# Optimization experiments

Measured on AMD Instinct MI355X. Metric: run time of the kernel, lower is better.

## Reference

```python
"""Two layers of a hybrid decoder trunk with parallel head groups (Hymba-style).

Each layer computes, with sandwich RMSNorm around both sub-layers:
  h   = RMSNorm_pre(x)
  p   = h @ W_in   (one combined projection; columns partitioned among 4 mixers)
  m   = concat[GLA(p_A), DiffAttn(p_B), S5(p_C), RG-LRU(p_D)] @ W_out
  x   = x + RMSNorm_post(m)
  x   = x + RMSNorm_post2(sqrelu_mlp(RMSNorm_pre2(x)))
All mixers are causal. Input x: (BATCH, SEQ, D_MODEL); output: (BATCH, SEQ, D_MODEL).
"""
import math
import jax, jax.numpy as jnp
from jax import lax
import numpy as np

D_MODEL = 1024
BATCH = 8
SEQ = 4096
DEPTH = 2

GROUP_WIDTH = D_MODEL // 4
D_MIX = 4 * GROUP_WIDTH
EPS = 1e-6

GLA_HEADS = 4
GLA_DK = GROUP_WIDTH // (2 * GLA_HEADS)
GLA_DV = GROUP_WIDTH // GLA_HEADS
GLA_GATE_RANK = 16
GLA_GATE_NORM = 16.0
GLA_CHUNK = 64

DIFF_HEADS = 4
DIFF_DH = GROUP_WIDTH // (2 * DIFF_HEADS)
DIFF_DV = 2 * DIFF_DH
DIFF_BLOCK = 128
ROPE_THETA = 10000.0

S5_CH = 16
S5_GROUPS = GROUP_WIDTH // S5_CH
S5_STATE = 64

LRU_WIDTH = GROUP_WIDTH
LRU_BLOCKS = 4
LRU_BLOCK = LRU_WIDTH // LRU_BLOCKS
LRU_CONV = 4
LRU_C = 8.0

D_FF = 4 * D_MODEL

SPLITS = (GLA_HEADS * GLA_DK, GLA_HEADS * GLA_DK, GLA_HEADS * GLA_DV, GLA_GATE_RANK, GLA_HEADS * GLA_DV,
          DIFF_HEADS * 2 * DIFF_DH, DIFF_HEADS * 2 * DIFF_DH, DIFF_HEADS * DIFF_DV,
          GROUP_WIDTH,
          LRU_WIDTH, LRU_WIDTH)
D_IN = sum(SPLITS)


def _rmsnorm(x, g):
    xf = x.astype(jnp.float32)
    y = xf * lax.rsqrt(jnp.mean(xf * xf, axis=-1, keepdims=True) + EPS) * g.astype(jnp.float32)
    return y.astype(x.dtype)


def _split_cols(p):
    offs = [int(o) for o in np.cumsum(SPLITS)[:-1]]
    return jnp.split(p, offs, axis=-1)


def _lin_combine(e1, e2):
    a1, b1 = e1
    a2, b2 = e2
    return (a2 * a1, a2 * b1 + b2)


def _gla(q, k, v, glr, og, w_gate, b_gate, norm_g):
    """Chunked GLA. q,k: (B,S,H*DK); v,og: (B,S,H*DV); glr: (B,S,rank). -> (B,S,H*DV)"""
    f32 = jnp.float32
    B, S, _ = q.shape
    H, DK, DV, C = GLA_HEADS, GLA_DK, GLA_DV, GLA_CHUNK
    NC = S // C

    def chunks(t, d):
        return t.astype(f32).reshape(B, NC, C, H, d).transpose(0, 3, 1, 2, 4)

    qc = chunks(q, DK) * (DK ** -0.5)
    kc = chunks(k, DK)
    vc = chunks(v, DV)
    g = jax.nn.log_sigmoid(glr.astype(f32) @ w_gate.astype(f32) + b_gate.astype(f32)) / GLA_GATE_NORM
    gc = g.reshape(B, NC, C, H, DK).transpose(0, 3, 1, 2, 4)
    bcum = jnp.cumsum(gc, axis=3)
    blast = bcum[:, :, :, -1:, :]
    q_dec = qc * jnp.exp(bcum)
    k_dec = kc * jnp.exp(-bcum)
    k_st = kc * jnp.exp(blast - bcum)
    mask = jnp.tril(jnp.ones((C, C), dtype=bool))
    attn = jnp.where(mask, jnp.einsum('bhncd,bhnjd->bhncj', q_dec, k_dec), 0.0)
    o = jnp.einsum('bhncj,bhnjv->bhncv', attn, vc)
    kv = jnp.einsum('bhncd,bhncv->bhndv', k_st, vc)
    dec = jnp.exp(blast[:, :, :, 0, :])

    def step(state, inp):
        d, kvn = inp
        return d[..., None] * state + kvn, state

    _, s_prev = lax.scan(step, jnp.zeros((B, H, DK, DV), f32),
                         (jnp.moveaxis(dec, 2, 0), jnp.moveaxis(kv, 2, 0)))
    s_prev = jnp.moveaxis(s_prev, 0, 2)
    o = o + jnp.einsum('bhncd,bhndv->bhncv', q_dec, s_prev)
    o = o.transpose(0, 2, 3, 1, 4).reshape(B, S, H, DV)
    o = _rmsnorm(o, norm_g) * jax.nn.silu(og.astype(f32).reshape(B, S, H, DV))
    return o.reshape(B, S, H * DV)


def _rope_tables(S, dh):
    inv = ROPE_THETA ** (-jnp.arange(0, dh, 2, dtype=jnp.float32) / dh)
    ang = jnp.arange(S, dtype=jnp.float32)[:, None] * inv[None, :]
    emb = jnp.concatenate([ang, ang], axis=-1)
    return jnp.cos(emb), jnp.sin(emb)


def _rope(x, cos, sin):
    c = cos[None, :, None, None, :].astype(x.dtype)
    s = sin[None, :, None, None, :].astype(x.dtype)
    x1, x2 = jnp.split(x, 2, axis=-1)
    return x * c + jnp.concatenate([-x2, x1], axis=-1) * s


def _diff_attn(q, k, v, lq1, lk1, lq2, lk2, norm_g, lam_init):
    """Causal differential attention, 128-query block sweep. -> (B,S,H*DV)"""
    f32 = jnp.float32
    B, S, _ = q.shape
    H, DH, DV, BLK = DIFF_HEADS, DIFF_DH, DIFF_DV, DIFF_BLOCK
    NB = S // BLK
    cos, sin = _rope_tables(S, DH)
    q = _rope(q.reshape(B, S, H, 2, DH), cos, sin) * (DH ** -0.5)
    k = _rope(k.reshape(B, S, H, 2, DH), cos, sin)
    v = v.reshape(B, S, H, DV)
    lam = (jnp.exp(jnp.sum(lq1.astype(f32) * lk1.astype(f32)))
           - jnp.exp(jnp.sum(lq2.astype(f32) * lk2.astype(f32))) + lam_init)
    qb = q.reshape(B, NB, BLK, H, 2, DH).transpose(1, 0, 2, 3, 4, 5)
    kpos = jnp.arange(S)

    def block(args):
        q_blk, i = args
        s = jnp.einsum('bqhcd,bkhcd->bhcqk', q_blk, k).astype(f32)
        qpos = i * BLK + jnp.arange(BLK)
        mask = kpos[None, :] <= qpos[:, None]
        p = jax.nn.softmax(jnp.where(mask, s, -jnp.inf), axis=-1)
        w = p[:, :, 0] - lam * p[:, :, 1]
        return jnp.einsum('bhqk,bkhv->bqhv', w.astype(v.dtype), v)

    o = lax.map(block, (qb, jnp.arange(NB)))
    o = o.transpose(1, 0, 2, 3, 4).reshape(B, S, H, DV)
    o = _rmsnorm(o, norm_g) * (1.0 - lam_init)
    return o.reshape(B, S, H * DV)


def _s5(u, log_step, a_re, a_im, b_re, b_im, c_re, c_im, d, w_glu, b_glu):
    """S5: groups of 16 channels drive one 64-dim complex diagonal state (ZOH). -> (B,S,W)"""
    f32 = jnp.float32
    B, S, W = u.shape
    G, P, CH = S5_GROUPS, S5_STATE, S5_CH
    uf = u.astype(f32)
    ug = uf.reshape(B, S, G, CH)
    step = jnp.exp(log_step.astype(f32))[:, None]
    lr, li = a_re.astype(f32), a_im.astype(f32)
    mag = jnp.exp(lr * step)
    ab_re = mag * jnp.cos(li * step)
    ab_im = mag * jnp.sin(li * step)
    den = lr * lr + li * li
    nr, ni = ab_re - 1.0, ab_im
    cr = (nr * lr + ni * li) / den
    ci = (ni * lr - nr * li) / den
    br, bi = b_re.astype(f32), b_im.astype(f32)
    bb_re = cr[..., None] * br - ci[..., None] * bi
    bb_im = cr[..., None] * bi + ci[..., None] * br
    bu_re = jnp.einsum('bsgh,gph->bsgp', ug, bb_re)
    bu_im = jnp.einsum('bsgh,gph->bsgp', ug, bb_im)
    ar = jnp.broadcast_to(ab_re[None, None], (1, S, G, P))
    ai = jnp.broadcast_to(ab_im[None, None], (1, S, G, P))

    def combine(e1, e2):
        a1r, a1i, b1r, b1i = e1
        a2r, a2i, b2r, b2i = e2
        return (a2r * a1r - a2i * a1i, a2r * a1i + a2i * a1r,
                a2r * b1r - a2i * b1i + b2r, a2r * b1i + a2i * b1r + b2i)

    _, _, xr, xi = lax.associative_scan(combine, (ar, ai, bu_re, bu_im), axis=1)
    y = (jnp.einsum('gqp,bsgp->bsgq', c_re.astype(f32), xr)
         - jnp.einsum('gqp,bsgp->bsgq', c_im.astype(f32), xi))
    y = y.reshape(B, S, W) + d.astype(f32) * uf
    y = jax.nn.gelu(y)
    return y * jax.nn.sigmoid(y @ w_glu.astype(f32) + b_glu.astype(f32))


def _rglru(xb, gate, conv_w, conv_b, w_a, b_a, w_x, b_x, lam):
    """Griffin recurrent block: conv4 -> RG-LRU, times GeLU gate branch. -> (B,S,W)"""
    f32 = jnp.float32
    B, S, W = xb.shape
    xc = lax.conv_general_dilated(xb.astype(f32), conv_w.astype(f32)[:, None, :],
                                  window_strides=(1,), padding=[(LRU_CONV - 1, 0)],
                                  dimension_numbers=('NWC', 'WIO', 'NWC'),
                                  feature_group_count=W) + conv_b.astype(f32)
    xr = xc.reshape(B, S, LRU_BLOCKS, LRU_BLOCK)
    r = jax.nn.sigmoid(jnp.einsum('bsnc,ncd->bsnd', xr, w_a.astype(f32)).reshape(B, S, W) + b_a.astype(f32))
    i = jax.nn.sigmoid(jnp.einsum('bsnc,ncd->bsnd', xr, w_x.astype(f32)).reshape(B, S, W) + b_x.astype(f32))
    log_a = -LRU_C * r * jax.nn.softplus(-lam.astype(f32))
    a = jnp.exp(log_a)
    mult = jnp.sqrt(jnp.maximum(-jnp.expm1(2.0 * log_a), 1e-12))
    _, h = lax.associative_scan(_lin_combine, (a, mult * (i * xc)), axis=1)
    return h * jax.nn.gelu(gate.astype(f32))


def setup_inputs(seed: int = 0) -> dict:
    key = jax.random.key(seed)
    ks = iter(jax.random.split(key, 48))
    f32 = jnp.float32
    L = DEPTH

    def nrm(shape, scale):
        return jax.random.normal(next(ks), shape, f32) * scale

    def gain(shape):
        return 1.0 + 0.01 * jax.random.normal(next(ks), shape, f32)

    x = nrm((BATCH, SEQ, D_MODEL), 1.0)
    ln_mix_pre = gain((L, D_MODEL))
    ln_mix_post = gain((L, D_MODEL))
    ln_ffn_pre = gain((L, D_MODEL))
    ln_ffn_post = gain((L, D_MODEL))
    w_in = nrm((L, D_MODEL, D_IN), D_MODEL ** -0.5)
    w_out = nrm((L, D_MIX, D_MODEL), D_MIX ** -0.5)
    gla_w_gate = nrm((L, GLA_GATE_RANK, GLA_HEADS * GLA_DK), GLA_GATE_RANK ** -0.5)
    gla_b_gate = nrm((L, GLA_HEADS * GLA_DK), 0.01)
    gla_norm = gain((L, GLA_DV))
    diff_lq1 = nrm((L, DIFF_DH), 0.1)
    diff_lk1 = nrm((L, DIFF_DH), 0.1)
    diff_lq2 = nrm((L, DIFF_DH), 0.1)
    diff_lk2 = nrm((L, DIFF_DH), 0.1)
    diff_norm = gain((L, DIFF_DV))
    s5_log_step = jax.random.uniform(next(ks), (L, S5_GROUPS), f32,
                                     minval=math.log(1e-3), maxval=math.log(1e-1))
    s5_a_re = -0.5 + nrm((L, S5_GROUPS, S5_STATE), 0.01)
    s5_a_im = math.pi * jnp.arange(S5_STATE, dtype=f32)[None, None, :] + nrm((L, S5_GROUPS, S5_STATE), 0.01)
    s5_b_re = nrm((L, S5_GROUPS, S5_STATE, S5_CH), (2 * S5_CH) ** -0.5)
    s5_b_im = nrm((L, S5_GROUPS, S5_STATE, S5_CH), (2 * S5_CH) ** -0.5)
    s5_c_re = nrm((L, S5_GROUPS, S5_CH, S5_STATE), (2 * S5_STATE) ** -0.5)
    s5_c_im = nrm((L, S5_GROUPS, S5_CH, S5_STATE), (2 * S5_STATE) ** -0.5)
    s5_d = nrm((L, GROUP_WIDTH), 1.0)
    s5_w_glu = nrm((L, GROUP_WIDTH, GROUP_WIDTH), GROUP_WIDTH ** -0.5)
    s5_b_glu = nrm((L, GROUP_WIDTH), 0.01)
    lru_conv_w = nrm((L, LRU_CONV, LRU_WIDTH), LRU_CONV ** -0.5)
    lru_conv_b = nrm((L, LRU_WIDTH), 0.01)
    lru_w_a = nrm((L, LRU_BLOCKS, LRU_BLOCK, LRU_BLOCK), LRU_BLOCK ** -0.5)
    lru_b_a = nrm((L, LRU_WIDTH), 0.01)
    lru_w_x = nrm((L, LRU_BLOCKS, LRU_BLOCK, LRU_BLOCK), LRU_BLOCK ** -0.5)
    lru_b_x = nrm((L, LRU_WIDTH), 0.01)
    a_pow = jax.random.uniform(next(ks), (L, LRU_WIDTH), f32, minval=0.9, maxval=0.999)
    a0 = a_pow ** (1.0 / LRU_C)
    lru_lambda = jnp.log(a0) - jnp.log1p(-a0)
    ffn_w1 = nrm((L, D_MODEL, D_FF), D_MODEL ** -0.5)
    ffn_w2 = nrm((L, D_FF, D_MODEL), D_FF ** -0.5)
    return {"x": x, "ln_mix_pre": ln_mix_pre, "ln_mix_post": ln_mix_post,
            "ln_ffn_pre": ln_ffn_pre, "ln_ffn_post": ln_ffn_post,
            "w_in": w_in, "w_out": w_out,
            "gla_w_gate": gla_w_gate, "gla_b_gate": gla_b_gate, "gla_norm": gla_norm,
            "diff_lq1": diff_lq1, "diff_lk1": diff_lk1, "diff_lq2": diff_lq2, "diff_lk2": diff_lk2,
            "diff_norm": diff_norm,
            "s5_log_step": s5_log_step, "s5_a_re": s5_a_re, "s5_a_im": s5_a_im,
            "s5_b_re": s5_b_re, "s5_b_im": s5_b_im, "s5_c_re": s5_c_re, "s5_c_im": s5_c_im,
            "s5_d": s5_d, "s5_w_glu": s5_w_glu, "s5_b_glu": s5_b_glu,
            "lru_conv_w": lru_conv_w, "lru_conv_b": lru_conv_b, "lru_w_a": lru_w_a, "lru_b_a": lru_b_a,
            "lru_w_x": lru_w_x, "lru_b_x": lru_b_x, "lru_lambda": lru_lambda,
            "ffn_w1": ffn_w1, "ffn_w2": ffn_w2}


def reference(x, ln_mix_pre, ln_mix_post, ln_ffn_pre, ln_ffn_post, w_in, w_out,
              gla_w_gate, gla_b_gate, gla_norm,
              diff_lq1, diff_lk1, diff_lq2, diff_lk2, diff_norm,
              s5_log_step, s5_a_re, s5_a_im, s5_b_re, s5_b_im, s5_c_re, s5_c_im,
              s5_d, s5_w_glu, s5_b_glu,
              lru_conv_w, lru_conv_b, lru_w_a, lru_b_a, lru_w_x, lru_b_x, lru_lambda,
              ffn_w1, ffn_w2):
    for l in range(DEPTH):
        lam_init = 0.8 - 0.6 * math.exp(-0.3 * l)
        h = _rmsnorm(x, ln_mix_pre[l])
        proj = h @ w_in[l]
        (g_q, g_k, g_v, g_lr, g_og, d_q, d_k, d_v, s_u, r_x, r_g) = _split_cols(proj)
        o_a = _gla(g_q, g_k, g_v, g_lr, g_og, gla_w_gate[l], gla_b_gate[l], gla_norm[l])
        o_b = _diff_attn(d_q, d_k, d_v, diff_lq1[l], diff_lk1[l], diff_lq2[l], diff_lk2[l],
                         diff_norm[l], lam_init)
        o_c = _s5(s_u, s5_log_step[l], s5_a_re[l], s5_a_im[l], s5_b_re[l], s5_b_im[l],
                  s5_c_re[l], s5_c_im[l], s5_d[l], s5_w_glu[l], s5_b_glu[l])
        o_d = _rglru(r_x, r_g, lru_conv_w[l], lru_conv_b[l], lru_w_a[l], lru_b_a[l],
                     lru_w_x[l], lru_b_x[l], lru_lambda[l])
        mix = jnp.concatenate([o_a.astype(x.dtype), o_b.astype(x.dtype),
                               o_c.astype(x.dtype), o_d.astype(x.dtype)], axis=-1) @ w_out[l]
        x = x + _rmsnorm(mix, ln_mix_post[l])
        h = _rmsnorm(x, ln_ffn_pre[l])
        f = jnp.square(jax.nn.relu(h @ ffn_w1[l])) @ ffn_w2[l]
        x = x + _rmsnorm(f, ln_ffn_post[l])
    return x
```

## Files before the change

kernel.hip:

```cpp
#include <hip/hip_runtime.h>
#include <hip/hip_cooperative_groups.h>
#include <cstdio>
#include <cstdint>
namespace cg = cooperative_groups;
#define DUP_MASK 0
namespace pg8 {
#define PG8_LAS __attribute__((address_space(3)))
typedef unsigned short bf16_t;
typedef short bf16x8 __attribute__((ext_vector_type(8)));
typedef float f32x4 __attribute__((ext_vector_type(4)));
typedef unsigned u32x4 __attribute__((ext_vector_type(4)));
constexpr int BM = 256, BK = 64, HALF = 128, HTB = HALF * BK * 2  , STAGE_BYTES = 8 * HTB, NXCD = 8, WGM = 8;

__host__ __device__ __forceinline__ int lds_byte(int r, int c) { const int st = (r >> 4) * 2 + (c >> 5), rr = r & 15, cc = c & 31, ob = rr * 64 + cc * 2; return st * 1024 + (ob ^ (((ob >> 9) & 1) << 5)); }
__host__ __device__ __forceinline__ void stage_rc(int b, int& R, int& C) { const int st = b / 1024, sb = b % 1024, swz = sb ^ (((sb >> 9) & 1) << 5); R = (st >> 1) * 16 + swz / 64; C = (st & 1) * 32 + (swz % 64) / 2; }
__host__ __device__ __forceinline__ int perm32(int rho) { const int n = rho >> 4, i = rho & 15; return 8 * (i >> 2) + 4 * n + (i & 3); }

struct Unit { int pm, pn; };
struct Gemm { const bf16_t* A; const bf16_t* Bt; int M, N, K; };

struct StaticOrder {
    int nM, nN, nwg, G, c;
    __host__ __device__ void init(int M, int N, int G_, int c_) { nM = M / BM; nN = N / BM; nwg = nM * nN; G = G_; c = c_; }
    __host__ __device__ bool next(int i, Unit& u) const {
        const long L = (long)i * G + c; if (L >= nwg) return false;
        int wgid = (int)L; { const int q = nwg / NXCD, r = nwg % NXCD, xcd = wgid % NXCD, off = wgid / NXCD; wgid = (xcd < r ? xcd * (q + 1) : r * (q + 1) + (xcd - r) * q) + off; }
        const int nig = WGM * nN, gid = wgid / nig, fm = gid * WGM, gsz = (nM - fm) < WGM ? (nM - fm) : WGM;
        u.pm = fm + ((wgid % nig) % gsz); u.pn = (wgid % nig) / gsz; return true;
    }
    __device__ __forceinline__ void a_ready(const Unit&) const {}
    __device__ __forceinline__ void done(const Unit&) const {}
};

__device__ __forceinline__ unsigned cvt_pk_bf16(float lo, float hi) { unsigned r; asm volatile("v_cvt_pk_bf16_f32 %0, %1, %2" : "=v"(r) : "v"(lo), "v"(hi)); return r; }
template <int ACT> struct EpiBf16 {
    static constexpr bool PERM = true, AFTER_DRAIN = false;
    bf16_t* O; int ldc;
    __device__ __forceinline__ void operator()(const f32x4 (&acc)[2][2][4][2], const Unit& u, int wr, int wc, int fr, int fq) const {
        const int row0 = u.pm * BM + wr * 64 + fr; const int col0 = u.pn * BM + wc * 32 + 8 * fq;
#pragma unroll
        for (int ai = 0; ai < 2; ++ai)
#pragma unroll
            for (int m = 0; m < 4; ++m) { bf16_t* rowp = O + (size_t)(row0 + ai * HALF + m * 16) * ldc + col0;
#pragma unroll
                for (int bj = 0; bj < 2; ++bj) { f32x4 v0 = acc[ai][bj][m][0], v1 = acc[ai][bj][m][1];
                    if (ACT == 2) {
#pragma unroll
                        for (int e = 0; e < 4; ++e) { float a = v0[e] > 0.f ? v0[e] : 0.f; v0[e] = a * a; float b = v1[e] > 0.f ? v1[e] : 0.f; v1[e] = b * b; } }
                    u32x4 w; w.x = cvt_pk_bf16(v0[0], v0[1]); w.y = cvt_pk_bf16(v0[2], v0[3]); w.z = cvt_pk_bf16(v1[0], v1[1]); w.w = cvt_pk_bf16(v1[2], v1[3]);
                    *(u32x4*)(rowp + bj * HALF) = w; } }
    }
    __device__ __forceinline__ void fused(f32x4 (&)[2][2][4][2], const Unit&, int, int, int, int, PG8_LAS unsigned char*, int, int) const {}
};
struct EpiGlu {
    static constexpr bool PERM = true, AFTER_DRAIN = false;
    const bf16_t* Y_; const float* bias_; bf16_t* O; int ldo, coff;
    __device__ __forceinline__ void operator()(const f32x4 (&acc)[2][2][4][2], const Unit& u, int wr, int wc, int fr, int fq) const {
        const int row0 = u.pm * BM + wr * 64 + fr; const int col0 = u.pn * BM + wc * 32 + 8 * fq;
        const float* bias = bias_; const bf16_t* Y = Y_; asm volatile("" : "+s"(bias), "+s"(Y));
#pragma unroll
        for (int ai = 0; ai < 2; ++ai)
#pragma unroll
            for (int m = 0; m < 4; ++m) { const size_t row = (size_t)(row0 + ai * HALF + m * 16);
#pragma unroll
                for (int bj = 0; bj < 2; ++bj) { const int c = col0 + bj * HALF;
                    const f32x4 v0 = acc[ai][bj][m][0], v1 = acc[ai][bj][m][1];
                    const f32x4 b0 = *(const f32x4*)(bias + c), b1 = *(const f32x4*)(bias + c + 4);
                    const u32x4 yv = *(const u32x4*)(Y + row * 256 + c);
                    float y[8], o[8];
                    y[0] = __uint_as_float(yv.x << 16); y[1] = __uint_as_float(yv.x & 0xffff0000u); y[2] = __uint_as_float(yv.y << 16); y[3] = __uint_as_float(yv.y & 0xffff0000u);
                    y[4] = __uint_as_float(yv.z << 16); y[5] = __uint_as_float(yv.z & 0xffff0000u); y[6] = __uint_as_float(yv.w << 16); y[7] = __uint_as_float(yv.w & 0xffff0000u);
#pragma unroll
                    for (int e = 0; e < 4; ++e) { o[e] = y[e] * __builtin_amdgcn_rcpf(1.f + __expf(-(v0[e] + b0[e]))); o[4 + e] = y[4 + e] * __builtin_amdgcn_rcpf(1.f + __expf(-(v1[e] + b1[e]))); }
                    u32x4 w; w.x = cvt_pk_bf16(o[0], o[1]); w.y = cvt_pk_bf16(o[2], o[3]); w.z = cvt_pk_bf16(o[4], o[5]); w.w = cvt_pk_bf16(o[6], o[7]);
                    *(u32x4*)(O + row * ldo + coff + c) = w; }
                asm volatile("" ::: "memory"); }
    }
    __device__ __forceinline__ void fused(f32x4 (&)[2][2][4][2], const Unit&, int, int, int, int, PG8_LAS unsigned char*, int, int) const {}
};
template <class Epi, class Sched, bool ALIGN_EPI = false, bool SP2 = false>
__device__ __forceinline__ void gemm_phase(PG8_LAS unsigned char* lds, const Gemm g, const Sched& S, const Epi& E) {
    int tid_l = threadIdx.x; asm volatile("" : "+v"(tid_l));
    const int tid = tid_l, wid = __builtin_amdgcn_readfirstlane(tid >> 6), lane = tid & 63, wr = wid >> 2, wc = wid & 3, fr = lane & 15, fq = lane >> 4;
    const int K = g.K, nt = K / BK;
    unsigned voffA[2], voffB[2];
#pragma unroll
    for (int i = 0; i < 2; ++i) { int R, C; stage_rc(tid * 16 + i * 8192, R, C); const int Rb = Epi::PERM ? ((R & ~31) + perm32(R & 31)) : R;
        voffA[i] = (unsigned)(R * K + C) * 2u; voffB[i] = (unsigned)(Rb * K + C) * 2u; }
    const size_t kstep = (size_t)(BK * 2);
    const size_t hstep = (size_t)HALF * K * 2;
    const size_t tstep = 2 * hstep;
    const unsigned ldsw = (unsigned)wid * 1024u;
    const int aoff = lds_byte(wr * 64 + fr, fq * 8), boff = lds_byte(wc * 32 + fr, fq * 8);
#define PG8_SA(b, h) (((b) * 2 + (h)) * HTB)
#define PG8_SB(b, h) ((4 + (b) * 2 + (h)) * HTB)
#define PG8_STAGE(bufoff, gbase, voff) do { _Pragma("unroll") for (int _i = 0; _i < 2; ++_i) \
        __builtin_amdgcn_global_load_lds((const unsigned*)((const char*)(gbase) + (voff)[_i]), (PG8_LAS unsigned*)(lds + (bufoff) + ldsw + _i * 8192), 16, 0, 0); } while (0)
#define PG8_LDA(dst, b, h) do { _Pragma("unroll") for (int m = 0; m < 4; ++m) _Pragma("unroll") for (int k = 0; k < 2; ++k) dst[m][k] = *(const PG8_LAS bf16x8*)(lds + PG8_SA(b, h) + aoff + m * 2048 + k * 1024); } while (0)
#define PG8_LDB(dst, b, h) do { _Pragma("unroll") for (int n = 0; n < 2; ++n) _Pragma("unroll") for (int k = 0; k < 2; ++k) dst[n][k] = *(const PG8_LAS bf16x8*)(lds + PG8_SB(b, h) + boff + n * 2048 + k * 1024); } while (0)
#define PG8_MMA(ai, bj, At, Bt) do { __builtin_amdgcn_s_setprio(1); _Pragma("unroll") for (int m = 0; m < 4; ++m) _Pragma("unroll") for (int n = 0; n < 2; ++n) _Pragma("unroll") for (int k = 0; k < 2; ++k) \
        acc[ai][bj][m][n] = __builtin_amdgcn_mfma_f32_16x16x32_bf16(Bt[n][k], At[m][k], acc[ai][bj][m][n], 0, 0, 0); __builtin_amdgcn_s_setprio(0); } while (0)
#define PG8_WAIT_V(n) asm volatile("s_waitcnt vmcnt(" #n ")" ::: "memory")
#define PG8_WAIT_L(n) asm volatile("s_waitcnt lgkmcnt(" #n ")" ::: "memory")
#define PG8_BAR __builtin_amdgcn_s_barrier()
#define PG8_SCHED __builtin_amdgcn_sched_barrier(0)
    Unit cur, nxt; int ui = 0;
    if (!S.next(0, cur)) return;
    f32x4 acc[2][2][4][2];
#pragma unroll
    for (int a = 0; a < 2; ++a)
#pragma unroll
        for (int b = 0; b < 2; ++b)
#pragma unroll
            for (int m = 0; m < 4; ++m)
#pragma unroll
                for (int n = 0; n < 2; ++n) acc[a][b][m][n] = (f32x4){0.f, 0.f, 0.f, 0.f};
    bf16x8 At[4][2], B0[2][2], B1[2][2];
    const char* cA = (const char*)g.A + (size_t)cur.pm * tstep; const char* cB = (const char*)g.Bt + (size_t)cur.pn * tstep;
    S.a_ready(cur);
    if constexpr (SP2) {
        PG8_STAGE(PG8_SB(0, 0), cB, voffB); PG8_STAGE(PG8_SB(0, 1), cB + hstep, voffB); PG8_STAGE(PG8_SA(0, 0), cA, voffA); PG8_STAGE(PG8_SA(0, 1), cA + hstep, voffA);
        if (wr == 1) PG8_BAR;
        PG8_WAIT_V(2); PG8_BAR;
        PG8_STAGE(PG8_SB(1, 0), cB + kstep, voffB); PG8_STAGE(PG8_SA(1, 0), cA + kstep, voffA); PG8_STAGE(PG8_SB(1, 1), cB + hstep + kstep, voffB);
        PG8_WAIT_V(6); PG8_BAR;
    } else {
        PG8_STAGE(PG8_SB(0, 0), cB, voffB); PG8_STAGE(PG8_SA(0, 0), cA, voffA); PG8_STAGE(PG8_SB(0, 1), cB + hstep, voffB); PG8_STAGE(PG8_SA(0, 1), cA + hstep, voffA);
        if (wr == 1) PG8_BAR;
        PG8_WAIT_V(4); PG8_BAR;
        PG8_STAGE(PG8_SB(1, 0), cB + kstep, voffB); PG8_STAGE(PG8_SA(1, 0), cA + kstep, voffA); PG8_STAGE(PG8_SB(1, 1), cB + hstep + kstep, voffB);
        PG8_WAIT_V(6); PG8_BAR;
    }
    for (;;) {
        const bool has_next = S.next(ui + 1, nxt);
        const char* nA = has_next ? (const char*)g.A + (size_t)nxt.pm * tstep : cA; const char* nB = has_next ? (const char*)g.Bt + (size_t)nxt.pn * tstep : cB;
        for (int t = 0; t < nt; t += 2) {
            const bool last = (t == nt - 2);
            const char* a1 = cA + (size_t)(t + 1) * kstep;
            const char* a2 = last ? nA : cA + (size_t)(t + 2) * kstep; const char* b2 = last ? nB : cB + (size_t)(t + 2) * kstep;
            const char* a3 = a2 + kstep; const char* b3 = b2 + kstep;
            if (last && has_next) S.a_ready(nxt);
            if constexpr (SP2) {
            PG8_LDB(B0, 0, 0); PG8_LDB(B1, 0, 1); PG8_SCHED; PG8_LDA(At, 0, 0); PG8_STAGE(PG8_SA(1, 1), a1 + hstep, voffA);
            PG8_WAIT_V(8); PG8_WAIT_L(0); PG8_BAR; PG8_MMA(0, 0, At, B0); PG8_MMA(0, 1, At, B1); PG8_BAR; PG8_SCHED;
            PG8_LDA(At, 0, 1); PG8_STAGE(PG8_SB(0, 0), b2, voffB); PG8_STAGE(PG8_SB(0, 1), b2 + hstep, voffB); PG8_STAGE(PG8_SA(0, 0), a2, voffA);
            PG8_WAIT_V(8); PG8_WAIT_L(0); PG8_BAR; PG8_MMA(1, 0, At, B0); PG8_MMA(1, 1, At, B1); PG8_BAR; PG8_SCHED;
            PG8_LDB(B0, 1, 0); PG8_LDB(B1, 1, 1); PG8_SCHED; PG8_LDA(At, 1, 0); PG8_STAGE(PG8_SA(0, 1), a2 + hstep, voffA);
            PG8_WAIT_V(8); PG8_WAIT_L(0); PG8_BAR; PG8_MMA(0, 0, At, B0); PG8_MMA(0, 1, At, B1); PG8_BAR; PG8_SCHED;
            PG8_LDA(At, 1, 1); PG8_STAGE(PG8_SB(1, 0), b3, voffB); PG8_STAGE(PG8_SB(1, 1), b3 + hstep, voffB); PG8_STAGE(PG8_SA(1, 0), a3, voffA);
            PG8_WAIT_V(8); PG8_WAIT_L(0); PG8_BAR; PG8_MMA(1, 0, At, B0); PG8_MMA(1, 1, At, B1); PG8_BAR; PG8_SCHED;
            } else {
            PG8_LDB(B0, 0, 0); PG8_SCHED; PG8_LDA(At, 0, 0); PG8_STAGE(PG8_SA(1, 1), a1 + hstep, voffA);
            PG8_WAIT_L(8); PG8_BAR; PG8_WAIT_L(0); PG8_MMA(0, 0, At, B0); PG8_BAR; PG8_SCHED;
            PG8_LDB(B1, 0, 1); PG8_STAGE(PG8_SB(0, 0), b2, voffB);
            PG8_BAR; PG8_WAIT_L(0); PG8_MMA(0, 1, At, B1); PG8_BAR;
            PG8_LDA(At, 0, 1); PG8_STAGE(PG8_SA(0, 0), a2, voffA);
            PG8_BAR; PG8_WAIT_L(0); PG8_MMA(1, 0, At, B0); PG8_BAR; PG8_SCHED;
            PG8_STAGE(PG8_SB(0, 1), b2 + hstep, voffB);
            PG8_WAIT_V(6); PG8_BAR; PG8_MMA(1, 1, At, B1); PG8_BAR;
            PG8_LDB(B0, 1, 0); PG8_SCHED; PG8_LDA(At, 1, 0); PG8_STAGE(PG8_SA(0, 1), a2 + hstep, voffA);
            PG8_WAIT_L(8); PG8_BAR; PG8_WAIT_L(0); PG8_MMA(0, 0, At, B0); PG8_BAR; PG8_SCHED;
            PG8_LDB(B1, 1, 1); PG8_STAGE(PG8_SB(1, 0), b3, voffB);
            PG8_BAR; PG8_WAIT_L(0); PG8_MMA(0, 1, At, B1); PG8_BAR;
            PG8_LDA(At, 1, 1); PG8_STAGE(PG8_SA(1, 0), a3, voffA);
            PG8_BAR; PG8_WAIT_L(0); PG8_MMA(1, 0, At, B0); PG8_BAR; PG8_SCHED;
            PG8_STAGE(PG8_SB(1, 1), b3 + hstep, voffB);
            PG8_WAIT_V(6); PG8_BAR; PG8_MMA(1, 1, At, B1); PG8_BAR;
            }
        }
        if constexpr (ALIGN_EPI) { if (wr == 0) PG8_BAR; }
        if constexpr (!Epi::AFTER_DRAIN) { E(acc, cur, wr, wc, fr, fq); S.done(cur); }
        if (!has_next) break;
#pragma unroll
        for (int a = 0; a < 2; ++a)
#pragma unroll
            for (int b = 0; b < 2; ++b)
#pragma unroll
                for (int m = 0; m < 4; ++m)
#pragma unroll
                    for (int n = 0; n < 2; ++n) acc[a][b][m][n] = (f32x4){0.f, 0.f, 0.f, 0.f};
        cur = nxt; cA = nA; cB = nB; ++ui;
        if constexpr (ALIGN_EPI) { if (wr == 1) PG8_BAR; }
    }
    PG8_WAIT_V(0);
    if constexpr (!ALIGN_EPI) { if (wr == 0) PG8_BAR; }
    PG8_BAR;
    if constexpr (Epi::AFTER_DRAIN) { E.fused(acc, cur, wr, wc, fr, fq, lds, wid, lane); S.done(cur); }
#undef PG8_SA
#undef PG8_SB
#undef PG8_STAGE
#undef PG8_LDA
#undef PG8_LDB
#undef PG8_MMA
#undef PG8_WAIT_V
#undef PG8_WAIT_L
#undef PG8_BAR
#undef PG8_SCHED
}
}
#include <hip/hip_bf16.h>
#include <cmath>
namespace attn_body {
using bf16=__hip_bfloat16;
using bf16x8=__attribute__((ext_vector_type(8)))short;
using s16x4=__attribute__((ext_vector_type(4)))short;
using f32x16=__attribute__((ext_vector_type(16)))float;
using u32x4=__attribute__((ext_vector_type(4)))unsigned;
constexpr int BATCH=8,NHEAD=8,SEQ=4096,D=64,PQ=512,PV=2560;
constexpr int NW=8,QBLK=32,QB=QBLK*NW,KVBLK=64,NQB=SEQ/QB;
constexpr int ATTN_UNIT_ROWS=QB;
__device__ __forceinline__ int crow(int r,int hi){return (r&3)+8*(r>>2)+4*hi;}
#define SBAR() __builtin_amdgcn_sched_barrier(0)
__device__ __forceinline__ void cmask(f32x16&p0,f32x16&p1,int jb,int qrel,int hi){
  const float NEG=-INFINITY; int kb=64*jb+4*hi;
  #pragma unroll
  for(int r=0;r<16;++r){int kv=kb+(r&3)+8*(r>>2); if(kv>qrel)p0[r]=NEG; if(kv+32>qrel)p1[r]=NEG;}
}

constexpr int NSLOT=3, SLOTB=8192;
constexpr int LDS_K=0, LDS_V=NSLOT*SLOTB, LDS_WS=2*NSLOT*SLOTB, LDS_OST=LDS_WS+NW*64*4, LDS_BYTES=LDS_OST+NW*4096;
constexpr float C2=0.17677669529663687f*1.4426950408889634f;
__device__ __forceinline__ void glds16(const void*gsrc,unsigned lds_dst){unsigned keep;
  asm volatile("s_mov_b32 %0, m0\n\ts_mov_b32 m0, %2\n\ts_nop 0\n\tglobal_load_lds_dwordx4 %1, off\n\ts_mov_b32 m0, %0":"=&s"(keep):"v"(gsrc),"s"(lds_dst):"memory");}
__device__ __forceinline__ float max3f(float a,float b,float c){float r;asm("v_max3_f32 %0, %1, %2, %3":"=v"(r):"v"(a),"v"(b),"v"(c));return r;}
__device__ __forceinline__ float max2f(float a,float b){float r;asm("v_max_f32_e32 %0, %1, %2":"=v"(r):"v"(a),"v"(b));return r;}
__device__ __forceinline__ float fadd_s(float a,float b){float r;asm("v_add_f32_e32 %0, %1, %2":"=v"(r):"v"(a),"v"(b));return r;}
__device__ __forceinline__ float fsub_s(float a,float b){float r;asm("v_sub_f32_e32 %0, %1, %2":"=v"(r):"v"(a),"v"(b));return r;}
typedef float f32x2_t __attribute__((ext_vector_type(2))); typedef __bf16 bf16x2_t __attribute__((ext_vector_type(2)));
__device__ __forceinline__ unsigned cvtpk_s(float lo,float hi){f32x2_t v={lo,hi};bf16x2_t b=__builtin_convertvector(v,bf16x2_t);return __builtin_bit_cast(unsigned,b);}
#define WAIT_BAR(N) asm volatile("s_waitcnt vmcnt(" #N ") lgkmcnt(0)\n\ts_barrier":::"memory")

__device__ __forceinline__ void qkt(f32x16&p0,f32x16&p1,const char*Kslot,const bf16x8*qr,const f32x16&negm,int r32,int hi){
  const char*kb=Kslot+hi*1024+r32*16;
  #pragma unroll
  for(int d0=0;d0<2;++d0){
    const bf16x8 b0=*reinterpret_cast<const bf16x8*>(kb+d0*2048);
    const bf16x8 b1=*reinterpret_cast<const bf16x8*>(kb+d0*2048+512);
    if(d0==0){p0=__builtin_amdgcn_mfma_f32_32x32x16_bf16(b0,qr[0],negm,0,0,0);p1=__builtin_amdgcn_mfma_f32_32x32x16_bf16(b1,qr[0],negm,0,0,0);}
    else{p0=__builtin_amdgcn_mfma_f32_32x32x16_bf16(b0,qr[d0],p0,0,0,0);p1=__builtin_amdgcn_mfma_f32_32x32x16_bf16(b1,qr[d0],p1,0,0,0);}}
}
typedef __attribute__((address_space(3))) const char* lds_cptr;
typedef short v4i16_t __attribute__((ext_vector_type(4)));
__device__ __forceinline__ void kload8(bf16x8*kf,lds_cptr kp){
  kf[0]=*(const __attribute__((address_space(3))) bf16x8*)(kp);      kf[1]=*(const __attribute__((address_space(3))) bf16x8*)(kp+512);
  kf[2]=*(const __attribute__((address_space(3))) bf16x8*)(kp+2048); kf[3]=*(const __attribute__((address_space(3))) bf16x8*)(kp+2560);
}
__device__ __forceinline__ void kload2(bf16x8*kf,lds_cptr kp,int j){ kf[2*j]=*(const __attribute__((address_space(3))) bf16x8*)(kp+j*2048); kf[2*j+1]=*(const __attribute__((address_space(3))) bf16x8*)(kp+j*2048+512); }
__device__ __forceinline__ s16x4 vtr(lds_cptr p){ return __builtin_bit_cast(s16x4,__builtin_amdgcn_ds_read_tr16_b64_v4i16((__attribute__((address_space(3))) v4i16_t*)p)); }
__device__ __forceinline__ float rowmax(const f32x16&p0,const f32x16&p1){
  float a=max3f(p0[0],p0[1],p1[0]),b=max3f(p0[2],p0[3],p1[1]);a=max3f(a,p1[2],p1[3]);
  #pragma unroll
  for(int r=4;r<16;r+=4){a=max3f(a,p0[r],p0[r+1]);b=max3f(b,p0[r+2],p0[r+3]);a=max3f(a,p1[r],p1[r+1]);b=max3f(b,p1[r+2],p1[r+3]);}
  const float m=max2f(a,b);
  auto rr=__builtin_amdgcn_permlane32_swap(__float_as_uint(m),__float_as_uint(m),false,false);
  return max2f(__uint_as_float(rr[0]),__uint_as_float(rr[1]));
}
__device__ __forceinline__ void pv(f32x16*o,int vb,bf16x8 pa0,bf16x8 pa1,bf16x8 pa2,bf16x8 pa3){
  #pragma unroll
  for(int d0=0;d0<2;++d0){s16x4 lo[4],hi[4];
    #pragma unroll
    for(int ks=0;ks<4;++ks){
      asm volatile("ds_read_b64_tr_b16 %0,%1 offset:%c2":"=&v"(lo[ks]):"v"(vb),"i"(d0*4096+ks*1024):"memory");
      asm volatile("ds_read_b64_tr_b16 %0,%1 offset:%c2":"=&v"(hi[ks]):"v"(vb),"i"(d0*4096+ks*1024+512):"memory");}
    asm volatile("s_waitcnt lgkmcnt(0)":::"memory");SBAR();
    #define PK(k) (bf16x8){lo[k][0],lo[k][1],lo[k][2],lo[k][3],hi[k][0],hi[k][1],hi[k][2],hi[k][3]}
    o[d0]=__builtin_amdgcn_mfma_f32_32x32x16_bf16(pa0,PK(0),o[d0],0,0,0);
    o[d0]=__builtin_amdgcn_mfma_f32_32x32x16_bf16(pa1,PK(1),o[d0],0,0,0);
    o[d0]=__builtin_amdgcn_mfma_f32_32x32x16_bf16(pa2,PK(2),o[d0],0,0,0);
    o[d0]=__builtin_amdgcn_mfma_f32_32x32x16_bf16(pa3,PK(3),o[d0],0,0,0);
    #undef PK
  }
}

#ifndef ATTN_STORE16
#define ATTN_STORE16(p,v) (*(u32x4*)(p)=(v))
#endif
template<int THRL> __device__ __forceinline__ void attn_unit(int b,int h,int qb,const bf16*Q,const bf16*__restrict__ K,const bf16*__restrict__ V,bf16*O,char*shm){
  int tid_l=threadIdx.x; asm volatile("":"+v"(tid_l));
  const int tid=tid_l,lane=tid&63,r32=lane&31,hi=lane>>5; const int wid=__builtin_amdgcn_readfirstlane(tid>>6);
  const long rowbase=(long)b*SEQ; const int q0=qb*QB;
  const bf16*Qw=Q+(rowbase+q0+wid*QBLK)*PQ+h*D;
  const bf16*Kh=K+rowbase*PQ+h*D,*Vh=V+rowbase*PV+(h>>1)*D;
  const unsigned lds0=(unsigned)(uintptr_t)shm;
  float*wsf=(float*)(shm+LDS_WS)+wid*64;
  const bf16*ksrc=Kh+(long)lane*PQ+wid*8;
  const bf16*vsrc=Vh+(long)(16*(wid&3)+(lane>>2))*PV+(wid>>2)*32+(lane&3)*8;
  const unsigned kdst=lds0+LDS_K+wid*1024, vdst=lds0+LDS_V+wid*1024;
  #define DMA_K(t,slot) glds16(ksrc+(long)(t)*KVBLK*PQ,(unsigned)__builtin_amdgcn_readfirstlane(kdst+(slot)))
  #define DMA_V(t,slot) glds16(vsrc+(long)(t)*KVBLK*PV,(unsigned)__builtin_amdgcn_readfirstlane(vdst+(slot)))
  const int vb0=(int)(lds0+LDS_V)+((lane>>4)&1)*32+(lane&3)*8+(4*hi+((lane&15)>>2))*64;
  const char*Kbase=shm+LDS_K; bf16x8 kf[8];
  const lds_cptr shm3=(lds_cptr)shm; const lds_cptr kp0=shm3+LDS_K+hi*1024+r32*16; const lds_cptr vp0=shm3+LDS_V+((lane>>4)&1)*32+(lane&3)*8+(4*hi+((lane&15)>>2))*64;
  const int NT=(q0+QB)/KVBLK;
  DMA_K(0,0);DMA_V(0,0);DMA_K(1,SLOTB);
  bf16x8 qr[4];
  #pragma unroll
  for(int d0=0;d0<2;++d0)qr[d0]=*reinterpret_cast<const bf16x8*>(&Qw[(long)r32*PQ+d0*16+hi*8]);
  float mhat=0.f,l_reg=0.f;f32x16 o[2];o[0]=f32x16{};o[1]=f32x16{};f32x16 negm=f32x16{};asm volatile("":"+v"(negm));
  const int qrel=wid*QBLK+r32;
  #define CMASK(P0,P1,t) do{int jb_=(t)-(NT-4); if(jb_>=0)cmask(P0,P1,jb_,qrel,hi);}while(0)
  bool resc=false;
  #define START(P0,P1) do{ const float rm=rowmax(P0,P1); resc=false; \
    { const float dl=rm; mhat=fadd_s(mhat,dl); \
      _Pragma("unroll") for(int r=0;r<16;++r){P0[r]=fsub_s(P0[r],dl);P1[r]=fsub_s(P1[r],dl);} \
      _Pragma("unroll") for(int r=0;r<16;++r)negm[r]=-mhat; asm volatile("":"+v"(negm)); } \
    _Pragma("unroll") for(int r=0;r<16;++r)P0[r]=__builtin_amdgcn_exp2f(P0[r]); }while(0)
  #define RESC() do{ if(resc){ asm volatile("s_waitcnt lgkmcnt(0)":::"memory"); \
      _Pragma("unroll") for(int d_=0;d_<2;++d_) _Pragma("unroll") for(int r=0;r<16;++r)o[d_][r]*=wsf[crow(r,hi)]; } }while(0)
  f32x16 pA0,pA1,pB0,pB1;
  int sl_prev=0,sl_cur=0,sl_next=SLOTB;
  #define ROT() do{sl_prev=sl_cur;sl_cur=sl_next;sl_next=(sl_next==(NSLOT-1)*SLOTB)?0:sl_next+SLOTB;}while(0)
  DMA_K(2,2*SLOTB);
  WAIT_BAR(3);
  qkt(pA0,pA1,Kbase,qr,negm,r32,hi);asm volatile("s_nop 15\n\ts_nop 7":"+v"(pA0),"+v"(pA1));CMASK(pA0,pA1,0);
  START(pA0,pA1);
  _Pragma("unroll") for(int r=0;r<16;++r)pA1[r]=__builtin_amdgcn_exp2f(pA1[r]);
  WAIT_BAR(0);
  DMA_K(3,0);DMA_V(1,SLOTB);
  ROT();
  kload8(kf,kp0+sl_cur);
  WAIT_BAR(2);
  s16x4 vlo[8],vhi[8]; u32x4 pw0,pw1,pw2,pw3;
  #define PKW(P,B) cvtpk_s(P[B],P[B+1])
  #define PAF(k) __builtin_bit_cast(bf16x8,pw##k)
  #define VFR(i) (bf16x8){vlo[i][0],vlo[i][1],vlo[i][2],vlo[i][3],vhi[i][0],vhi[i][1],vhi[i][2],vhi[i][3]}
  #define PIN(x) asm volatile("":"+v"(x))
  #define MX3(a,b,c) __builtin_fmaxf(__builtin_fmaxf((a),(b)),(c))
  #define GAPA(MF,A0,A1,A2,A3,W0,W1,PW) do{ MF; sacc+=A0; sacc+=A1; sacc+=A2; sacc+=A3; PIN(sacc); W0; W1; PIN(PW); SBAR(); }while(0)
  #define EX(v) __builtin_amdgcn_exp2f(v)
  #define GAPB(MF,X,B) do{ MF; X[B]=EX(X[B]); X[B+1]=EX(X[B+1]); X[B+2]=EX(X[B+2]); X[B+3]=EX(X[B+3]); PIN(X); SBAR(); }while(0)
  #define VRD(i) do{ vlo[i]=vtr(vp_+(((i)>>2)*4096+((i)&3)*1024)); vhi[i]=vtr(vp_+(((i)>>2)*4096+((i)&3)*1024+512)); }while(0)
  #define KRD(G,j) do{ if(G){ kload2(kf,kp0+sl_next,j); SBAR(); } }while(0)
  #define STEP(C0,C1,P0,P1,t,GK,GV,GL) do{ SBAR(); \
    const lds_cptr vp_=vp0+sl_prev; \
    VRD(0); SBAR(); float sacc=(P0[0]+P0[1]); \
    GAPA(C0=__builtin_amdgcn_mfma_f32_32x32x16_bf16(kf[0],qr[0],negm,0,0,0), P0[2],P0[3],P0[4],P0[5],     pw0[0]=PKW(P0,0), pw0[1]=PKW(P0,2), pw0); \
    VRD(4); SBAR(); GAPA(C1=__builtin_amdgcn_mfma_f32_32x32x16_bf16(kf[1],qr[0],negm,0,0,0), P0[6],P0[7],P0[8],P0[9],     pw0[2]=PKW(P0,4), pw0[3]=PKW(P0,6), pw0); \
    VRD(1); SBAR(); GAPA(C0=__builtin_amdgcn_mfma_f32_32x32x16_bf16(kf[2],qr[1],C0,0,0,0),   P0[10],P0[11],P0[12],P0[13], pw1[0]=PKW(P0,8), pw1[1]=PKW(P0,10), pw1); \
    VRD(5); SBAR(); GAPA(C1=__builtin_amdgcn_mfma_f32_32x32x16_bf16(kf[3],qr[1],C1,0,0,0),   P0[14],P0[15],P1[0],P1[1],   pw1[2]=PKW(P0,12),pw1[3]=PKW(P0,14), pw1); \
    VRD(2); SBAR(); GAPA((void)0,   P1[2],P1[3],P1[4],P1[5],     pw2[0]=PKW(P1,0), pw2[1]=PKW(P1,2), pw2); \
    VRD(6); SBAR(); GAPA((void)0,   P1[6],P1[7],P1[8],P1[9],     pw2[2]=PKW(P1,4), pw2[3]=PKW(P1,6), pw2); \
    VRD(3); SBAR(); GAPA((void)0,   P1[10],P1[11],P1[12],P1[13], pw3[0]=PKW(P1,8), pw3[1]=PKW(P1,10), pw3); \
    VRD(7); SBAR(); GAPA((void)0,   P1[14],P1[15],0.f,0.f,       pw3[2]=PKW(P1,12),pw3[3]=PKW(P1,14), pw3); \
    l_reg+=sacc; \
    if(GK){DMA_K((t)+3,sl_cur);} if(GV){DMA_V((t)+1,sl_next);} \
    CMASK(C0,C1,t); \
    { float a=MX3(C0[0],C0[1],C1[0]),b=MX3(C0[2],C0[3],C1[1]); a=MX3(a,C1[2],C1[3]); \
      _Pragma("unroll") for(int r=4;r<16;r+=4){a=MX3(a,C0[r],C0[r+1]);b=MX3(b,C0[r+2],C0[r+3]);a=MX3(a,C1[r],C1[r+1]);b=MX3(b,C1[r+2],C1[r+3]);} \
      float rm=__builtin_fmaxf(a,b); { auto rr=__builtin_amdgcn_permlane32_swap(__float_as_uint(rm),__float_as_uint(rm),false,false); rm=__builtin_fmaxf(__uint_as_float(rr[0]),__uint_as_float(rr[1])); } \
      resc=false; \
      if(__builtin_expect(__any(rm>(float)THRL),0)){ const float dl=__builtin_fmaxf(rm,0.f); mhat+=dl; \
        _Pragma("unroll") for(int r=0;r<16;++r){C0[r]-=dl;C1[r]-=dl;} \
        _Pragma("unroll") for(int r=0;r<16;++r)negm[r]=-mhat; asm volatile("":"+v"(negm)); \
        const float f=__builtin_amdgcn_exp2f(-dl); l_reg*=f; if(hi==0)wsf[r32]=f; resc=true; } } \
    SBAR(); \
    GAPB(o[0]=__builtin_amdgcn_mfma_f32_32x32x16_bf16(PAF(0),VFR(0),o[0],0,0,0), C0,0); \
    GAPB(o[1]=__builtin_amdgcn_mfma_f32_32x32x16_bf16(PAF(0),VFR(4),o[1],0,0,0), C0,4); \
    KRD(GL,0); GAPB(o[0]=__builtin_amdgcn_mfma_f32_32x32x16_bf16(PAF(1),VFR(1),o[0],0,0,0), C0,8); \
    KRD(GL,1); GAPB(o[1]=__builtin_amdgcn_mfma_f32_32x32x16_bf16(PAF(1),VFR(5),o[1],0,0,0), C0,12); \
    GAPB(o[0]=__builtin_amdgcn_mfma_f32_32x32x16_bf16(PAF(2),VFR(2),o[0],0,0,0), C1,0); \
    GAPB(o[1]=__builtin_amdgcn_mfma_f32_32x32x16_bf16(PAF(2),VFR(6),o[1],0,0,0), C1,4); \
    GAPB(o[0]=__builtin_amdgcn_mfma_f32_32x32x16_bf16(PAF(3),VFR(3),o[0],0,0,0), C1,8); \
    GAPB(o[1]=__builtin_amdgcn_mfma_f32_32x32x16_bf16(PAF(3),VFR(7),o[1],0,0,0), C1,12); \
    }while(0)
  int t=1;
  #undef CMASK
  #define CMASK(P0,P1,t) do{}while(0)
  for(;t+5<NT;t+=2){
    STEP(pB0,pB1,pA0,pA1,t,true,true,true);     WAIT_BAR(2); RESC(); ROT();
    STEP(pA0,pA1,pB0,pB1,t+1,true,true,true);   WAIT_BAR(2); RESC(); ROT();
  }
  #undef CMASK
  #define CMASK(P0,P1,t) do{int jb_=(t)-(NT-4); if(jb_>=0)cmask(P0,P1,jb_,qrel,hi);}while(0)
  #define ENDW(tt) do{ if((tt)+3<NT){WAIT_BAR(2);} else if((tt)+2<NT){WAIT_BAR(1);} else {WAIT_BAR(0);} }while(0)
  for(;t+1<NT;t+=2){
    STEP(pB0,pB1,pA0,pA1,t,(t+3<NT),(t+1<NT),(t+1<NT));       ENDW(t);   RESC(); ROT();
    STEP(pA0,pA1,pB0,pB1,t+1,(t+4<NT),(t+2<NT),(t+2<NT));     ENDW(t+1); RESC(); ROT();
  }
  STEP(pB0,pB1,pA0,pA1,NT-1,false,false,false); RESC();
  { float sacc=pB0[0]+pB0[1]; _Pragma("unroll") for(int r=2;r<16;++r)sacc+=pB0[r]; _Pragma("unroll") for(int r=0;r<16;++r)sacc+=pB1[r]; l_reg+=sacc;
    pw0=(u32x4){PKW(pB0,0),PKW(pB0,2),PKW(pB0,4),PKW(pB0,6)};pw1=(u32x4){PKW(pB0,8),PKW(pB0,10),PKW(pB0,12),PKW(pB0,14)};pw2=(u32x4){PKW(pB1,0),PKW(pB1,2),PKW(pB1,4),PKW(pB1,6)};pw3=(u32x4){PKW(pB1,8),PKW(pB1,10),PKW(pB1,12),PKW(pB1,14)};
    SBAR(); pv(o,vb0+sl_cur,PAF(0),PAF(1),PAF(2),PAF(3)); }
  #undef PKW
  #undef PAF
  #undef VFR
  #undef PIN
  #undef MX3
  #undef GAPA
  #undef GAPB
  #undef EX
  #undef VRD
  #undef KRD
  #undef STEP
  #undef ENDW
  {auto rr=__builtin_amdgcn_permlane32_swap(__float_as_uint(l_reg),__float_as_uint(l_reg),false,false);l_reg=__uint_as_float(rr[0])+__uint_as_float(rr[1]);}
  if(hi==0)wsf[32+r32]=l_reg;asm volatile("s_waitcnt lgkmcnt(0)":::"memory");
  float rli[16];
  #pragma unroll
  for(int r=0;r<16;++r)rli[r]=__builtin_amdgcn_rcpf(wsf[32+crow(r,hi)]);
  bf16*Ow=O+(rowbase+q0+wid*QBLK)*PQ+h*D;
  { bf16*stg=(bf16*)(shm+LDS_OST)+wid*2048;
    #pragma unroll
    for(int r=0;r<16;++r){const int orow=crow(r,hi);
      #pragma unroll
      for(int d0=0;d0<2;++d0)stg[orow*64+d0*32+r32]=__float2bfloat16(o[d0][r]*rli[r]);}
    asm volatile("s_waitcnt lgkmcnt(0)":::"memory");
    #pragma unroll
    for(int i=0;i<4;++i){const int row=i*8+(lane>>3),ch=lane&7; const u32x4 v=*(const u32x4*)(stg+row*64+ch*8); ATTN_STORE16(Ow+(long)row*PQ+ch*8,v);} }
  asm volatile("s_waitcnt lgkmcnt(0)\n\ts_barrier":::"memory");
  #undef DMA_K
  #undef DMA_V
  #undef CMASK
  #undef START
  #undef RESC
  #undef ROT
}
constexpr int ATTN_LDS_BYTES=LDS_BYTES;
struct AttnTensors { const bf16* Q; const bf16* K; const bf16* V; bf16* O; };
struct AttnUnit { int bh; int qb; };
struct StaticOrder {
  int vcu,G;
  __device__ __forceinline__ explicit StaticOrder(int grid,int block):vcu((grid%8==0)?(block%8)*(grid/8)+block/8:block),G(grid){}
  __device__ __forceinline__ bool next(int i,AttnUnit&u)const{
    if(G==256){ if(i>=4)return false; const int s=vcu&3; u.bh=vcu>>2; u.qb=(i==0)?s:(i==1)?7-s:(i==2)?8+s:15-s; return true; }
    const int L=i*G+vcu; if(L>=BATCH*NHEAD*NQB)return false; u.bh=L/NQB; u.qb=NQB-1-(L%NQB); return true; }
  __device__ __forceinline__ void a_ready(const AttnUnit&)const{}
  __device__ __forceinline__ void done(const AttnUnit&)const{}
};
template<class Sched,int THRL=8> __device__ __forceinline__ void attn_phase(char*lds,const AttnTensors&T,const Sched&S){
  AttnUnit u;
  for(int i=0;S.next(i,u);++i){ S.a_ready(u); attn_unit<THRL>(u.bh/NHEAD,u.bh%NHEAD,u.qb,T.Q,T.K,T.V,T.O,lds); S.done(u); }
}
#undef SBAR
#undef WAIT_BAR
}
#define LAS __attribute__((address_space(3)))
typedef unsigned short bf16;
typedef float f32x4 __attribute__((ext_vector_type(4)));
typedef unsigned u32x4 __attribute__((ext_vector_type(4)));
typedef unsigned u32x2 __attribute__((ext_vector_type(2)));
constexpr int NB = 8, SEQ = 4096, T = NB * SEQ, DM = 1024, DFF = 4096, PP = 2560, NLAYER = 2, NWAVES = 8;
constexpr float EPS = 1e-6f;
constexpr int C_GQ = 0, C_GK = 128, C_GV = 256, C_GOG = 512, C_DQ = 768, C_DK = 1024, C_DV = 1280, C_SU = 1536, C_RX = 1792, C_RG = 2048, C_GLR = 2304;
__host__ __device__ __forceinline__ int win_src_col(int c) { return c < 512 ? c : (c < 2304 ? c + 16 : (c < 2320 ? 512 + (c - 2304) : -1)); }
constexpr size_t MiB = 1u << 20;
constexpr size_t WS_ROPE = 1 * MiB;
constexpr size_t WS_S5E = 2 * MiB;
constexpr size_t WS_LRUP = 3 * MiB;
constexpr size_t WS_LRUE = WS_LRUP + 512 * 1024;
constexpr size_t WS_GDEC = 4 * MiB;
constexpr size_t WS_WGLU = 5 * MiB;
constexpr size_t WS_WIN = 8 * MiB;
constexpr size_t WS_WOUT = 18 * MiB;
constexpr size_t WS_W1 = 22 * MiB;
constexpr size_t WS_W2 = 38 * MiB;
constexpr size_t WS_XF = 56 * MiB;
constexpr size_t WS_MIXO = 120 * MiB;
constexpr size_t WS_YS5 = 184 * MiB;
constexpr size_t WS_GLAS = 200 * MiB;
constexpr size_t WS_PROJ = 216 * MiB;
constexpr size_t WS_QP = 376 * MiB;
constexpr size_t WS_KP = 408 * MiB;
constexpr size_t WS_LH = 440 * MiB;
constexpr size_t WS_CP = 456 * MiB;
constexpr size_t WS_HID = 216 * MiB;
constexpr size_t WS_OP = 472 * MiB;
constexpr size_t WS_END = 504 * MiB;
constexpr int WLDS = 18432;
constexpr int LDS_BYTES = NWAVES * WLDS;
static_assert(LDS_BYTES >= pg8::STAGE_BYTES && LDS_BYTES >= attn_body::ATTN_LDS_BYTES, "lds");

__device__ __forceinline__ float bf2f(unsigned short b) { return __uint_as_float((unsigned)b << 16); }
__device__ __forceinline__ unsigned pk2(float lo, float hi) { return pg8::cvt_pk_bf16(lo, hi); }
__device__ __forceinline__ void unpack8(const u32x4 v, float* f) {
    f[0] = __uint_as_float(v.x << 16); f[1] = __uint_as_float(v.x & 0xffff0000u); f[2] = __uint_as_float(v.y << 16); f[3] = __uint_as_float(v.y & 0xffff0000u);
    f[4] = __uint_as_float(v.z << 16); f[5] = __uint_as_float(v.z & 0xffff0000u); f[6] = __uint_as_float(v.w << 16); f[7] = __uint_as_float(v.w & 0xffff0000u); }
__device__ __forceinline__ u32x4 pack8(const float* f) { u32x4 w; w.x = pk2(f[0], f[1]); w.y = pk2(f[2], f[3]); w.z = pk2(f[4], f[5]); w.w = pk2(f[6], f[7]); return w; }
__device__ __forceinline__ float sigmoidf_(float z) { return 1.f / (1.f + __expf(-z)); }
__device__ __forceinline__ float gelu_tanh(float x) { return x / (1.f + __expf(-1.5957691216057308f * (x + 0.044715f * x * x * x))); }
__device__ __forceinline__ float wave_sum(float v) {
#pragma unroll
    for (int o = 1; o < 64; o <<= 1) v += __shfl_xor(v, o);
    return v; }
#define WSYNC() asm volatile("s_waitcnt lgkmcnt(0)" ::: "memory")

struct Args { const float* in[34]; float* out; unsigned char* ws; };
typedef const float* const __attribute__((address_space(4)))* KIn;

template <bool WINMAP> __device__ __forceinline__ void transpose_item(const float* W, int K, int Nsrc, int Npad, bf16* WT, LAS float* scr, int item, int lane) {
    const int nblk = Npad / 32, kb = item / nblk, nb = item % nblk, k0 = 64 * kb, n0 = 32 * nb;
    const int nd = n0 + (lane & 31); const int ns = WINMAP ? win_src_col(nd) : nd;
#pragma unroll 8
    for (int i = 0; i < 32; ++i) { const int kk = 2 * i + (lane >> 5); scr[kk * 33 + (lane & 31)] = (ns >= 0) ? W[(size_t)(k0 + kk) * Nsrc + ns] : 0.f; }
    WSYNC();
    const int c = lane & 7;
#pragma unroll
    for (int j = 0; j < 4; ++j) { const int n = (lane >> 3) + 8 * j; const LAS float* s = scr + (8 * c) * 33 + n;
        u32x4 o; o.x = pk2(s[0 * 33], s[1 * 33]); o.y = pk2(s[2 * 33], s[3 * 33]); o.z = pk2(s[4 * 33], s[5 * 33]); o.w = pk2(s[6 * 33], s[7 * 33]);
        *(u32x4*)(WT + (size_t)(n0 + n) * K + k0 + 8 * c) = o; }
    WSYNC();
}
__device__ __forceinline__ void row_norm_to_bf16(const f32x4 (&v)[4], const float* g, bf16* orow, int lane) {
    float s = 0.f;
#pragma unroll
    for (int j = 0; j < 4; ++j) s += (v[j].x * v[j].x + v[j].y * v[j].y) + (v[j].z * v[j].z + v[j].w * v[j].w);
    const float rstd = rsqrtf(wave_sum(s) * (1.f / DM) + EPS);
#pragma unroll
    for (int j = 0; j < 4; ++j) { const f32x4 gg = *(const f32x4*)(g + 256 * j + 4 * lane);
        u32x2 w; w.x = pk2(v[j].x * rstd * gg.x, v[j].y * rstd * gg.y); w.y = pk2(v[j].z * rstd * gg.z, v[j].w * rstd * gg.w);
        *(u32x2*)(orow + 256 * j + 4 * lane) = w; }
}
__device__ __forceinline__ void phase_norm(const float* x, const float* g, bf16* XN, int gw, int NGW, int lane) {
    for (int m = gw; m < T; m += NGW) { f32x4 v[4];
#pragma unroll
        for (int j = 0; j < 4; ++j) v[j] = *(const f32x4*)(x + (size_t)m * DM + 256 * j + 4 * lane);
        row_norm_to_bf16(v, g, XN + (size_t)m * DM, lane); }
}
__device__ __forceinline__ void phase_res_norm(const float* xsrc, float* xdst, const bf16* Fb, const float* gpost, const float* gnext, bf16* XN, int gw, int NGW, int lane) {
    for (int m = gw; m < T; m += NGW) { f32x4 f[4], v[4]; float s = 0.f;
#pragma unroll
        for (int j = 0; j < 4; ++j) { const u32x2 w = *(const u32x2*)(Fb + (size_t)m * DM + 256 * j + 4 * lane);
            f[j].x = __uint_as_float(w.x << 16); f[j].y = __uint_as_float(w.x & 0xffff0000u); f[j].z = __uint_as_float(w.y << 16); f[j].w = __uint_as_float(w.y & 0xffff0000u);
            s += (f[j].x * f[j].x + f[j].y * f[j].y) + (f[j].z * f[j].z + f[j].w * f[j].w);
            v[j] = *(const f32x4*)(xsrc + (size_t)m * DM + 256 * j + 4 * lane); }
        const float rstd = rsqrtf(wave_sum(s) * (1.f / DM) + EPS);
#pragma unroll
        for (int j = 0; j < 4; ++j) { const f32x4 gg = *(const f32x4*)(gpost + 256 * j + 4 * lane);
            v[j].x += f[j].x * rstd * gg.x; v[j].y += f[j].y * rstd * gg.y; v[j].z += f[j].z * rstd * gg.z; v[j].w += f[j].w * rstd * gg.w;
            *(f32x4*)(xdst + (size_t)m * DM + 256 * j + 4 * lane) = v[j]; }
        if (gnext) row_norm_to_bf16(v, gnext, XN + (size_t)m * DM, lane); }
}
__device__ __forceinline__ void phase_rope(const bf16* proj, const float* tab, bf16* QP, bf16* KP, int gid, int gsz) {
    for (int idx = gid; idx < T * 32; idx += gsz) {
        const int row = idx >> 5, r = idx & 31, qk = r >> 4, hp = (r >> 1) & 7, d0 = (r & 1) * 8, pos = row & (SEQ - 1);
        const bf16* src = proj + (size_t)row * PP + (qk ? C_DK : C_DQ) + hp * 32 + d0;
        float x1[8], x2[8], o1[8], o2[8]; unpack8(*(const u32x4*)src, x1); unpack8(*(const u32x4*)(src + 16), x2);
        const float* tp = tab + pos * 32 + d0; const float sc = qk ? 1.f : attn_body::C2;
        const f32x4 c0 = *(const f32x4*)tp, c1 = *(const f32x4*)(tp + 4), s0 = *(const f32x4*)(tp + 16), s1 = *(const f32x4*)(tp + 20);
        const float cs[8] = {c0.x, c0.y, c0.z, c0.w, c1.x, c1.y, c1.z, c1.w}, sn[8] = {s0.x, s0.y, s0.z, s0.w, s1.x, s1.y, s1.z, s1.w};
#pragma unroll
        for (int i = 0; i < 8; ++i) { o1[i] = (x1[i] * cs[i] - x2[i] * sn[i]) * sc; o2[i] = (x2[i] * cs[i] + x1[i] * sn[i]) * sc; }
        bf16* dst = (qk ? KP : QP) + (size_t)row * 512 + hp * 64 + d0;
        *(u32x4*)dst = pack8(o1); *(u32x4*)(dst + 16) = pack8(o2);
        }
}
__device__ __forceinline__ void gla_gates(const bf16* prow, const float* wg, const float* bg, int h, int lane, float (&bc)[32], LAS float* Wst) {
#pragma unroll
    for (int r = 0; r < 8; ++r) { const int i = r * 64 + lane; Wst[i] = wg[(i >> 5) * 128 + h * 32 + (i & 31)]; }
    if (lane < 32) Wst[512 + lane] = bg[h * 32 + lane];
    float glr[16]; unpack8(*(const u32x4*)(prow + C_GLR), glr); unpack8(*(const u32x4*)(prow + C_GLR + 8), glr + 8);
    WSYNC();
#pragma unroll
    for (int d4 = 0; d4 < 8; ++d4) { f32x4 z = *(const LAS f32x4*)(Wst + 512 + 4 * d4);
#pragma unroll
        for (int r = 0; r < 16; ++r) { const f32x4 w = *(const LAS f32x4*)(Wst + r * 32 + 4 * d4); z += w * glr[r]; }
#pragma unroll
        for (int e = 0; e < 4; ++e) bc[4 * d4 + e] = (fminf(z[e], 0.f) - log1pf(__expf(-fabsf(z[e])))) * (1.f / 16.f); }
    WSYNC();
#pragma unroll
    for (int d = 0; d < 32; ++d) { float v = bc[d];
#pragma unroll
        for (int off = 1; off < 64; off <<= 1) { const float t = __shfl_up(v, off); if (lane >= off) v += t; }
        bc[d] = v; }
}
__device__ __forceinline__ void gla_local_unit(int u, const bf16* proj, const float* wg, const float* bg, float* KV, float* DEC, LAS unsigned char* wl, int lane) {
    const int b = u >> 8, h = (u >> 6) & 3, n = u & 63; const size_t row = (size_t)b * SEQ + n * 64 + lane; const bf16* prow = proj + row * PP;
    LAS float* A = (LAS float*)wl; LAS bf16* Bv = (LAS bf16*)(wl + 9216);
    float bc[32]; gla_gates(prow, wg, bg, h, lane, bc, (LAS float*)(wl + 9216));
    float k[32];
#pragma unroll
    for (int i = 0; i < 4; ++i) unpack8(*(const u32x4*)(prow + C_GK + h * 32 + 8 * i), k + 8 * i);
#pragma unroll
    for (int d4 = 0; d4 < 8; ++d4) { f32x4 w;
#pragma unroll
        for (int e = 0; e < 4; ++e) { const int d = 4 * d4 + e; const float bl = __shfl(bc[d], 63); w[e] = k[d] * __expf(bl - bc[d]); }
        *(LAS f32x4*)(A + lane * 36 + 4 * d4) = w; }
#pragma unroll
    for (int i = 0; i < 8; ++i) *(LAS u32x4*)(Bv + lane * 64 + 8 * i) = *(const u32x4*)(prow + C_GV + h * 64 + 8 * i);
    WSYNC();
    float acc[32];
#pragma unroll
    for (int d = 0; d < 32; ++d) acc[d] = 0.f;
    for (int j = 0; j < 64; ++j) { const float vv = bf2f(Bv[j * 64 + lane]);
#pragma unroll
        for (int d4 = 0; d4 < 8; ++d4) { const f32x4 k4 = *(const LAS f32x4*)(A + j * 36 + 4 * d4);
#pragma unroll
            for (int e = 0; e < 4; ++e) acc[4 * d4 + e] += k4[e] * vv; } }
#pragma unroll
    for (int d = 0; d < 32; ++d) KV[((size_t)u * 32 + d) * 64 + lane] = acc[d];
    if (lane == 63) {
#pragma unroll
        for (int d = 0; d < 32; ++d) DEC[u * 32 + d] = __expf(bc[d]); }
    WSYNC();
}
__device__ __forceinline__ void gla_out_unit(int u, const bf16* proj, const float* wg, const float* bg, const float* gn, const float* SP, bf16* MIXO, LAS unsigned char* wl, int lane) {
    const int b = u >> 8, h = (u >> 6) & 3, n = u & 63; const size_t row = (size_t)b * SEQ + n * 64 + lane; const bf16* prow = proj + row * PP;
    LAS float* A = (LAS float*)wl; LAS bf16* Bv = (LAS bf16*)(wl + 9216);
    float bc[32]; gla_gates(prow, wg, bg, h, lane, bc, (LAS float*)(wl + 9216));
    float qd[32];
    { float k[32], q[32];
#pragma unroll
      for (int i = 0; i < 4; ++i) { unpack8(*(const u32x4*)(prow + C_GK + h * 32 + 8 * i), k + 8 * i); unpack8(*(const u32x4*)(prow + C_GQ + h * 32 + 8 * i), q + 8 * i); }
#pragma unroll
      for (int d4 = 0; d4 < 8; ++d4) { f32x4 w;
#pragma unroll
          for (int e = 0; e < 4; ++e) { const int d = 4 * d4 + e; const float ex = __expf(bc[d]); qd[d] = q[d] * 0.17677669529663687f * ex; w[e] = k[d] * __expf(-bc[d]); }
          *(LAS f32x4*)(A + lane * 36 + 4 * d4) = w; } }
#pragma unroll
    for (int i = 0; i < 8; ++i) *(LAS u32x4*)(Bv + lane * 64 + 8 * i) = *(const u32x4*)(prow + C_GV + h * 64 + 8 * i);
    WSYNC();
    float o[64];
#pragma unroll
    for (int v = 0; v < 64; ++v) o[v] = 0.f;
    for (int i = 0; i < 64; ++i) { float a = 0.f;
#pragma unroll
        for (int d4 = 0; d4 < 8; ++d4) { const f32x4 k4 = *(const LAS f32x4*)(A + i * 36 + 4 * d4);
#pragma unroll
            for (int e = 0; e < 4; ++e) a += qd[4 * d4 + e] * k4[e]; }
        a = (i <= lane) ? a : 0.f;
#pragma unroll
        for (int v8 = 0; v8 < 8; ++v8) { float vv[8]; unpack8(*(const LAS u32x4*)(Bv + i * 64 + 8 * v8), vv);
#pragma unroll
            for (int e = 0; e < 8; ++e) o[8 * v8 + e] += a * vv[e]; } }
    WSYNC();
    const float* sp = SP + (size_t)u * 2048;
#pragma unroll 8
    for (int d = 0; d < 32; ++d) A[d * 64 + lane] = sp[d * 64 + lane];
    WSYNC();
#pragma unroll
    for (int d = 0; d < 32; ++d) {
#pragma unroll
        for (int v4 = 0; v4 < 16; ++v4) { const f32x4 s4 = *(const LAS f32x4*)(A + d * 64 + 4 * v4);
#pragma unroll
            for (int e = 0; e < 4; ++e) o[4 * v4 + e] += qd[d] * s4[e]; } }
    float ss = 0.f;
#pragma unroll
    for (int v = 0; v < 64; ++v) ss += o[v] * o[v];
    const float rstd = rsqrtf(ss * (1.f / 64.f) + EPS);
#pragma unroll
    for (int v8 = 0; v8 < 8; ++v8) { float og[8], w[8]; unpack8(*(const u32x4*)(prow + C_GOG + h * 64 + 8 * v8), og);
#pragma unroll
        for (int e = 0; e < 8; ++e) { const float z = og[e]; w[e] = o[8 * v8 + e] * rstd * gn[8 * v8 + e] * (z * sigmoidf_(z)); }
        *(u32x4*)(MIXO + row * DM + h * 64 + 8 * v8) = pack8(w); }
    WSYNC();
}
struct S5P { float abr, abi; float bbr[16], bbi[16]; };
__device__ __forceinline__ void s5_ab(KIn in, int l, int g, int p, float& abr, float& abi, float& cr, float& ci) {
    const float step = __expf(in[15][l * 16 + g]); const float lr = in[16][(l * 16 + g) * 64 + p], li = in[17][(l * 16 + g) * 64 + p];
    const float mag = expf(lr * step); abr = mag * cosf(li * step); abi = mag * sinf(li * step);
    const float den = lr * lr + li * li, nr = abr - 1.f, ni = abi; cr = (nr * lr + ni * li) / den; ci = (ni * lr - nr * li) / den;
}
__device__ __forceinline__ void s5_params(KIn in, int l, int g, int p, S5P& P) {
    float cr, ci; s5_ab(in, l, g, p, P.abr, P.abi, cr, ci);
    const float* br = in[18] + ((size_t)(l * 16 + g) * 64 + p) * 16; const float* bi = in[19] + ((size_t)(l * 16 + g) * 64 + p) * 16;
#pragma unroll
    for (int h4 = 0; h4 < 4; ++h4) { const f32x4 r = *(const f32x4*)(br + 4 * h4), i = *(const f32x4*)(bi + 4 * h4);
#pragma unroll
        for (int e = 0; e < 4; ++e) { P.bbr[4 * h4 + e] = cr * r[e] - ci * i[e]; P.bbi[4 * h4 + e] = cr * i[e] + ci * r[e]; } }
}
__device__ __forceinline__ void s5_step(const S5P& P, const LAS float* urow, float& xr, float& xi) {
    float br = 0.f, bi = 0.f;
#pragma unroll
    for (int h4 = 0; h4 < 4; ++h4) { const f32x4 u4 = *(const LAS f32x4*)(urow + 4 * h4);
#pragma unroll
        for (int e = 0; e < 4; ++e) { br += P.bbr[4 * h4 + e] * u4[e]; bi += P.bbi[4 * h4 + e] * u4[e]; } }
    const float nr = P.abr * xr - P.abi * xi + br, ni = P.abr * xi + P.abi * xr + bi; xr = nr; xi = ni;
}
__device__ __forceinline__ void s5_local_unit(int u, int l, KIn in, const bf16* proj, float* E, LAS unsigned char* wl, int lane) {
    const int b = u >> 8, g = (u >> 4) & 15, c = u & 15; const size_t r0 = (size_t)b * SEQ + c * 256;
    LAS float* U = (LAS float*)wl;
    S5P P; s5_params(in, l, g, lane, P);
#pragma unroll
    for (int it = 0; it < 8; ++it) { const int tok = it * 32 + (lane >> 1), hf = lane & 1; float f[8];
        unpack8(*(const u32x4*)(proj + (r0 + tok) * PP + C_SU + g * 16 + hf * 8), f);
        *(LAS f32x4*)(U + tok * 16 + hf * 8) = (f32x4){f[0], f[1], f[2], f[3]}; *(LAS f32x4*)(U + tok * 16 + hf * 8 + 4) = (f32x4){f[4], f[5], f[6], f[7]}; }
    WSYNC();
    float xr = 0.f, xi = 0.f;
#pragma unroll 4
    for (int t = 0; t < 256; ++t) s5_step(P, U + t * 16, xr, xi);
    E[((size_t)u * 64 + lane) * 2] = xr; E[((size_t)u * 64 + lane) * 2 + 1] = xi;
    WSYNC();
}
__device__ __forceinline__ void s5_out_unit(int u, int l, KIn in, const bf16* proj, const float* E, bf16* YS, LAS unsigned char* wl, int lane) {
    const int b = u >> 8, g = (u >> 4) & 15, c = u & 15; const size_t r0 = (size_t)b * SEQ + c * 256;
    LAS float* XR = (LAS float*)wl; LAS float* XI = XR + 16 * 68; LAS float* U = XI + 16 * 68; LAS float* Cm = U + 256;
    S5P P; s5_params(in, l, g, lane, P);
    { const float* cre = in[20] + (size_t)(l * 16 + g) * 1024; const float* cim = in[21] + (size_t)(l * 16 + g) * 1024;
#pragma unroll 4
      for (int q = 0; q < 16; ++q) { Cm[lane * 32 + q] = cre[q * 64 + lane]; Cm[lane * 32 + 16 + q] = cim[q * 64 + lane]; } }
    float xr = 0.f, xi = 0.f;
    { float ar = P.abr, ai = P.abi;
#pragma unroll
      for (int s = 0; s < 8; ++s) { const float nr = ar * ar - ai * ai, ni = 2.f * ar * ai; ar = nr; ai = ni; }
      for (int cc = 0; cc < c; ++cc) { const size_t idx = ((size_t)(u - c + cc) * 64 + lane) * 2; const float er = E[idx], ei = E[idx + 1];
          const float nr = ar * xr - ai * xi + er, ni = ar * xi + ai * xr + ei; xr = nr; xi = ni; } }
    const int t = lane & 15, qq = lane >> 4;
    const f32x4 dv = *(const f32x4*)(in[22] + l * 256 + g * 16 + qq * 4);
    for (int tt = 0; tt < 16; ++tt) {
        if (lane < 32) { const int tok = lane >> 1, hf = lane & 1; float f[8];
            unpack8(*(const u32x4*)(proj + (r0 + tt * 16 + tok) * PP + C_SU + g * 16 + hf * 8), f);
            *(LAS f32x4*)(U + tok * 16 + hf * 8) = (f32x4){f[0], f[1], f[2], f[3]}; *(LAS f32x4*)(U + tok * 16 + hf * 8 + 4) = (f32x4){f[4], f[5], f[6], f[7]}; }
        WSYNC();
#pragma unroll 4
        for (int s = 0; s < 16; ++s) { s5_step(P, U + s * 16, xr, xi); XR[s * 68 + lane] = xr; XI[s * 68 + lane] = xi; }
        WSYNC();
        f32x4 y = {0.f, 0.f, 0.f, 0.f};
#pragma unroll 4
        for (int p4 = 0; p4 < 16; ++p4) { const f32x4 a = *(const LAS f32x4*)(XR + t * 68 + 4 * p4), bb = *(const LAS f32x4*)(XI + t * 68 + 4 * p4);
#pragma unroll
            for (int e = 0; e < 4; ++e) { const f32x4 cr4 = *(const LAS f32x4*)(Cm + (4 * p4 + e) * 32 + qq * 4), ci4 = *(const LAS f32x4*)(Cm + (4 * p4 + e) * 32 + 16 + qq * 4);
                y += cr4 * a[e] - ci4 * bb[e]; } }
        const f32x4 uu = *(const LAS f32x4*)(U + t * 16 + qq * 4);
        y += dv * uu;
        u32x2 w; w.x = pk2(gelu_tanh(y.x), gelu_tanh(y.y)); w.y = pk2(gelu_tanh(y.z), gelu_tanh(y.w));
        *(u32x2*)(YS + (r0 + tt * 16 + t) * 256 + g * 16 + qq * 4) = w;
        WSYNC();
    }
}
__device__ __forceinline__ void lru_local_unit(int u, int l, KIn in, const bf16* proj, float* PR, float* EN, bf16* LH, bf16* CP, LAS unsigned char* wl, int lane) {
    const int b = u >> 8, n = (u >> 6) & 3, c = u & 63, col = n * 64 + lane; const size_t r0 = (size_t)b * SEQ + c * 64;
    LAS float* XC = (LAS float*)wl;
    const float* cw = in[25] + l * 1024; const float cw0 = cw[col], cw1 = cw[256 + col], cw2 = cw[512 + col], cw3 = cw[768 + col], cb = in[26][l * 256 + col];
    const bf16* xp = proj + r0 * PP + C_RX + col;
    float xm3 = 0.f, xm2 = 0.f, xm1 = 0.f;
    if (c > 0) { xm3 = bf2f(*(xp - 3 * PP)); xm2 = bf2f(*(xp - 2 * PP)); xm1 = bf2f(*(xp - PP)); }
#pragma unroll 8
    for (int t = 0; t < 64; ++t) { const float xt = bf2f(xp[(size_t)t * PP]); XC[t * 64 + lane] = cb + cw0 * xm3 + cw1 * xm2 + cw2 * xm1 + cw3 * xt; xm3 = xm2; xm2 = xm1; xm1 = xt; }
    float wa[64], wx[64];
    { const float* pa = in[27] + (size_t)(l * 4 + n) * 4096 + lane; const float* px = in[29] + (size_t)(l * 4 + n) * 4096 + lane;
#pragma unroll
      for (int k = 0; k < 64; ++k) { wa[k] = pa[k * 64]; wx[k] = px[k * 64]; } }
    const float ba = in[28][l * 256 + col], bx = in[30][l * 256 + col];
    const float sp8 = -8.f * log1pf(expf(-in[31][l * 256 + col]));
    WSYNC();
    float h = 0.f, cp = 1.f;
    for (int t = 0; t < 64; ++t) { float ra = ba, ia = bx;
#pragma unroll
        for (int k4 = 0; k4 < 16; ++k4) { const f32x4 x4 = *(const LAS f32x4*)(XC + t * 64 + 4 * k4);
#pragma unroll
            for (int e = 0; e < 4; ++e) { ra += x4[e] * wa[4 * k4 + e]; ia += x4[e] * wx[4 * k4 + e]; } }
        const float own = XC[t * 64 + lane];
        const float r = sigmoidf_(ra), ig = sigmoidf_(ia), la = sp8 * r, a = __expf(la), mult = sqrtf(fmaxf(-expm1f(2.f * la), 1e-12f));
        h = a * h + mult * ig * own; cp *= a;
        LH[(r0 + t) * 256 + col] = (bf16)(pk2(h, 0.f) & 0xffffu); CP[(r0 + t) * 256 + col] = (bf16)(pk2(cp, 0.f) & 0xffffu); }
    PR[(size_t)(b * 64 + c) * 256 + col] = cp; EN[(size_t)(b * 64 + c) * 256 + col] = h;
    WSYNC();
}
__device__ __forceinline__ void phase_carries(float* GLAS, const float* GDEC, const float* LRUP, float* LRUE, int gid, int gsz) {
    for (int e = gid; e < 65536 + 2048; e += gsz) {
        if (e < 65536) { const int bh = e >> 11, dv = e & 2047, d = dv >> 6; float S = 0.f;
            for (int n = 0; n < 64; ++n) { const size_t idx = ((size_t)(bh * 64 + n)) * 2048 + dv; const float kv = GLAS[idx], dc = GDEC[(bh * 64 + n) * 32 + d]; GLAS[idx] = S; S = dc * S + kv; }
        } else { const int q = e - 65536, b = q >> 8, col = q & 255; float H = 0.f;
            for (int c = 0; c < 64; ++c) { const size_t idx = (size_t)(b * 64 + c) * 256 + col; const float p = LRUP[idx], en = LRUE[idx]; LRUE[idx] = H; H = p * H + en; } }
    }
}
__device__ __forceinline__ void phase_lru_out(const bf16* proj, const bf16* LH, const bf16* CP, const float* HIN, bf16* MIXO, int gid, int gsz) {
    for (int idx = gid; idx < T * 32; idx += gsz) { const int row = idx >> 5, c8 = (idx & 31) * 8, b = row >> 12, ch = (row & (SEQ - 1)) >> 6;
        float lh[8], cp[8], gt[8], o[8]; unpack8(*(const u32x4*)(LH + (size_t)row * 256 + c8), lh); unpack8(*(const u32x4*)(CP + (size_t)row * 256 + c8), cp);
        unpack8(*(const u32x4*)(proj + (size_t)row * PP + C_RG + c8), gt);
        const float* hp = HIN + (size_t)(b * 64 + ch) * 256 + c8; const f32x4 h0 = *(const f32x4*)hp, h1 = *(const f32x4*)(hp + 4);
        const float hin[8] = {h0.x, h0.y, h0.z, h0.w, h1.x, h1.y, h1.z, h1.w};
#pragma unroll
        for (int e = 0; e < 8; ++e) o[e] = (lh[e] + cp[e] * hin[e]) * gelu_tanh(gt[e]);
        *(u32x4*)(MIXO + (size_t)row * DM + 768 + c8) = pack8(o); }
}
__device__ __forceinline__ void phase_diff_out(int l, KIn in, const bf16* OP, bf16* MIXO, int gid, int gsz) {
    float s1 = 0.f, s2 = 0.f;
    for (int i = 0; i < 32; ++i) { s1 += in[10][l * 32 + i] * in[11][l * 32 + i]; s2 += in[12][l * 32 + i] * in[13][l * 32 + i]; }
    const float lam_init = 0.8f - 0.6f * expf(-0.3f * (float)l), lam = expf(s1) - expf(s2) + lam_init, osc = 1.f - lam_init;
    const float* dn = in[14] + l * 64;
    for (int idx = gid; idx < T * 32; idx += gsz) { const int row = idx >> 5, h = (idx >> 3) & 3, v8 = (idx & 7) * 8;
        float a[8], bq[8], o[8]; unpack8(*(const u32x4*)(OP + (size_t)row * 512 + (2 * h) * 64 + v8), a); unpack8(*(const u32x4*)(OP + (size_t)row * 512 + (2 * h + 1) * 64 + v8), bq);
        float ss = 0.f;
#pragma unroll
        for (int e = 0; e < 8; ++e) { o[e] = a[e] - lam * bq[e]; ss += o[e] * o[e]; }
        ss += __shfl_xor(ss, 1); ss += __shfl_xor(ss, 2); ss += __shfl_xor(ss, 4);
        const float rstd = rsqrtf(ss * (1.f / 64.f) + EPS) * osc;
#pragma unroll
        for (int e = 0; e < 8; ++e) o[e] = o[e] * rstd * dn[v8 + e];
        *(u32x4*)(MIXO + (size_t)row * DM + 256 + h * 64 + v8) = pack8(o); }
}

__device__ __forceinline__ void phase_glu_gate(const bf16* YS, const bf16* ZG, const float* bias, bf16* MIXO, int gid, int gsz) {
    for (int idx = gid; idx < T * 32; idx += gsz) { const int row = idx >> 5, c8 = (idx & 31) * 8;
        float y[8], z[8], o[8]; unpack8(*(const u32x4*)(YS + (size_t)row * 256 + c8), y); unpack8(*(const u32x4*)(ZG + (size_t)row * 256 + c8), z);
        const f32x4 b0 = *(const f32x4*)(bias + c8), b1 = *(const f32x4*)(bias + c8 + 4); const float bb[8] = {b0.x, b0.y, b0.z, b0.w, b1.x, b1.y, b1.z, b1.w};
#pragma unroll
        for (int e = 0; e < 8; ++e) o[e] = y[e] * sigmoidf_(z[e] + bb[e]);
        *(u32x4*)(MIXO + (size_t)row * DM + 512 + c8) = pack8(o); }
}

#define XB_TMO      128
#define XB_XCNT(j)  (256  + 64 * (j))
#define XB_XSUB(j)  (1280 + 64 * (j))
#define XB_XGEN(j)  (2304 + 64 * (j))
#define XB_TOP      3328
#define XB_TOPGEN   3392
#define XCD_BAR_WORDS 3456
#define XB_SPIN_CAP (1u << 18)

__device__ __forceinline__ unsigned xb_ld(unsigned* p)              { return __hip_atomic_load(p, __ATOMIC_RELAXED, __HIP_MEMORY_SCOPE_AGENT); }
__device__ __forceinline__ unsigned xb_add(unsigned* p, unsigned v) { return __hip_atomic_fetch_add(p, v, __ATOMIC_RELAXED, __HIP_MEMORY_SCOPE_AGENT); }
__device__ __forceinline__ unsigned xb_xcc_id() { return (unsigned)__builtin_amdgcn_s_getreg((3 << 11) | 20) & 0xFu; }
#define XB_SPIN(cond, bar) do { unsigned _sp = 0; while (cond) { __builtin_amdgcn_s_sleep(1); \
    if ((++_sp & 255u) == 0u) { if (xb_ld(&(bar)[XB_TMO])) break; if (_sp > XB_SPIN_CAP) { atomicAdd(&(bar)[XB_TMO], 1u); break; } } } } while (0)

struct XcdBarrier {
    unsigned* bar; unsigned x;
    volatile LAS unsigned* st;
};

__device__ __forceinline__ XcdBarrier xcd_barrier_post(unsigned* bar, volatile LAS unsigned* st) {
    XcdBarrier b; b.bar = bar; b.x = xb_xcc_id(); b.st = st;
    if (threadIdx.x == 0) (void)xb_add(&bar[XB_XCNT(b.x)], 1u);
    return b;
}
__device__ __forceinline__ void xcd_barrier_complete(unsigned* bar, unsigned x, unsigned& nloc, unsigned& nx) {
    const unsigned G = gridDim.x * gridDim.y * gridDim.z;
    unsigned sum, cnt, mine, sp = 0u;
    for (;;) {
        sum = 0u; cnt = 0u; mine = 0u;
#pragma unroll
        for (unsigned j = 0; j < 16; ++j) { const unsigned c = xb_ld(&bar[XB_XCNT(j)]); sum += c; cnt += (c > 0u) ? 1u : 0u; mine = (j == x) ? c : mine; }
        if (sum == G) break;
        __builtin_amdgcn_s_sleep(1);
        if ((++sp & 255u) == 0u) { if (xb_ld(&bar[XB_TMO])) break; if (sp > XB_SPIN_CAP) { atomicAdd(&bar[XB_TMO], 1u); break; } }
    }
    nloc = mine > 0u ? mine : 1u; nx = cnt > 0u ? cnt : 1u;
}

__device__ __forceinline__ void xcd_barrier(const XcdBarrier& b) {
    asm volatile("s_waitcnt vmcnt(0)" ::: "memory");
    __syncthreads();
    if (threadIdx.x == 0) {
        unsigned* bar = b.bar;
        __builtin_amdgcn_s_waitcnt(0);
        unsigned nloc = b.st[0], nx = b.st[1];
        if (nloc == 0u) { xcd_barrier_complete(bar, b.x, nloc, nx); b.st[0] = nloc; b.st[1] = nx; }
        const unsigned old = xb_add(&bar[XB_XSUB(b.x)], 1u);
        const unsigned gen = old / nloc;
        if (old + 1u == (gen + 1u) * nloc) {
            __builtin_amdgcn_fence(__ATOMIC_RELEASE, "agent");
            asm volatile("s_waitcnt vmcnt(0)" ::: "memory");
            const unsigned og = xb_add(&bar[XB_TOP], 1u);
            const unsigned tg = og / nx;
            if (og + 1u == (tg + 1u) * nx) xb_add(&bar[XB_TOPGEN], 1u);
            else XB_SPIN(xb_ld(&bar[XB_TOPGEN]) == tg, bar);
            __builtin_amdgcn_fence(__ATOMIC_ACQUIRE, "agent");
            xb_add(&bar[XB_XGEN(b.x)], 1u);
            asm volatile("s_waitcnt vmcnt(0)" ::: "memory");
        } else {
            XB_SPIN(xb_ld(&bar[XB_XGEN(b.x)]) == gen, bar);
            __builtin_amdgcn_fence(__ATOMIC_ACQUIRE, "agent");
            asm volatile("s_waitcnt vmcnt(0)" ::: "memory");
        }
    }
    __syncthreads();
}

constexpr size_t WS_CTL = 0;
constexpr int CTL_ZERO_BYTES = 16384;
constexpr int BAR_LDS_OFF = LDS_BYTES;
constexpr int LDS_ALLOC = LDS_BYTES + 256;
#define GRID_BAR() do { XcdBarrier b_; { auto kq_ = __builtin_amdgcn_kernarg_segment_ptr(); asm volatile("" : "+s"(kq_)); b_.bar = (unsigned*)(((KIn)kq_)[35]); } \
    b_.x = xb_xcc_id(); b_.st = (volatile LAS unsigned*)(lds + BAR_LDS_OFF); xcd_barrier(b_); } while (0)
#define PH_BEGIN { int tid_ = threadIdx.x; asm volatile("" : "+v"(tid_)); KIn in; { auto kp_ = __builtin_amdgcn_kernarg_segment_ptr(); asm volatile("" : "+s"(kp_)); in = (KIn)kp_; } \
    float* out = (float*)in[34]; unsigned char* ws = (unsigned char*)in[35]; \
    const int tid = tid_, lane = tid & 63, wave = __builtin_amdgcn_readfirstlane(tid >> 6); int G_ = gridDim.x, bx_ = blockIdx.x; asm volatile("" : "+s"(G_), "+s"(bx_)); const int G = G_, bx = bx_; \
    const int gw = bx * NWAVES + wave, NGW = G * NWAVES, gid = bx * (NWAVES * 64) + tid, gsz = G * NWAVES * 64; LAS unsigned char* wl = lds + wave * WLDS; \
    (void)lane; (void)gw; (void)NGW; (void)gid; (void)gsz; (void)wl; (void)ws; (void)out;
#define PH_END }
#ifndef DUP_MASK
#define DUP_MASK 0
#endif
#define RUN(bit, ...) do { __VA_ARGS__ if (DUP_MASK & (bit)) { __syncthreads(); __VA_ARGS__ } } while (0)
#define WSB(off) ((bf16*)(ws + (off)))
#define WSF(off) ((float*)(ws + (off)))
__global__ void __launch_bounds__(NWAVES * 64) fwd_megakernel(Args args) {
    extern __shared__ __attribute__((aligned(16))) unsigned char lds_raw[];
    cg::grid_group grid = cg::this_grid();
    LAS unsigned char* lds = (LAS unsigned char*)lds_raw;
    if (threadIdx.x < 2) ((volatile LAS unsigned*)(lds + BAR_LDS_OFF))[threadIdx.x] = 0u;
    __syncthreads();
    { auto kq_ = __builtin_amdgcn_kernarg_segment_ptr(); (void)xcd_barrier_post((unsigned*)(((KIn)kq_)[35]), (volatile LAS unsigned*)(lds + BAR_LDS_OFF)); }

    RUN(16, PH_BEGIN
        LAS float* scr = (LAS float*)wl;
        constexpr int I_IN = 16 * 80, I_OUT = 16 * 32, I_1 = 16 * 128, I_2 = 64 * 32, I_G = 4 * 8, I_L = I_IN + I_OUT + I_1 + I_2 + I_G;
        for (int it = gw; it < NLAYER * I_L; it += NGW) { const int l = it / I_L; int r = it % I_L;
            if (r < I_IN) { transpose_item<true>(in[5] + (size_t)l * DM * 2320, DM, 2320, PP, WSB(WS_WIN) + (size_t)l * PP * DM, scr, r, lane); continue; } r -= I_IN;
            if (r < I_OUT) { transpose_item<false>(in[6] + (size_t)l * DM * DM, DM, DM, DM, WSB(WS_WOUT) + (size_t)l * DM * DM, scr, r, lane); continue; } r -= I_OUT;
            if (r < I_1) { transpose_item<false>(in[32] + (size_t)l * DM * DFF, DM, DFF, DFF, WSB(WS_W1) + (size_t)l * DM * DFF, scr, r, lane); continue; } r -= I_1;
            if (r < I_2) { transpose_item<false>(in[33] + (size_t)l * DM * DFF, DFF, DM, DM, WSB(WS_W2) + (size_t)l * DM * DFF, scr, r, lane); continue; } r -= I_2;
            transpose_item<false>(in[23] + (size_t)l * 65536, 256, 256, 256, WSB(WS_WGLU) + (size_t)l * 65536, scr, r, lane); }
        float* ROPE = WSF(WS_ROPE);
        for (int idx = gid; idx < SEQ * 16; idx += gsz) { const int pos = idx >> 4, j = idx & 15; const float inv = powf(10000.f, -(float)j * (1.f / 16.f)); const float ang = (float)pos * inv;
            ROPE[pos * 32 + j] = cosf(ang); ROPE[pos * 32 + 16 + j] = sinf(ang); }
        phase_norm(in[0], in[1], WSB(WS_XF), gw, NGW, lane);
    PH_END);
    grid.sync();
#pragma unroll
    for (int l = 0; l < NLAYER; ++l) {
        RUN(1, PH_BEGIN
          pg8::Gemm g{WSB(WS_XF), WSB(WS_WIN) + (size_t)l * PP * DM, T, PP, DM}; pg8::StaticOrder S; S.init(T, PP, G, bx);
          pg8::EpiBf16<0> E{WSB(WS_PROJ), PP}; pg8::gemm_phase<pg8::EpiBf16<0>, pg8::StaticOrder, true, true>(lds, g, S, E);
        PH_END);
        GRID_BAR();
        RUN(2, PH_BEGIN phase_rope(WSB(WS_PROJ), WSF(WS_ROPE), WSB(WS_QP), WSB(WS_KP), gid, gsz); PH_END);
        RUN(2, PH_BEGIN for (int u = gw; u < 2048; u += NGW) gla_local_unit(u, WSB(WS_PROJ), in[7] + l * 2048, in[8] + l * 128, WSF(WS_GLAS), WSF(WS_GDEC), wl, lane); PH_END);
        RUN(2, PH_BEGIN for (int u = gw; u < 2048; u += NGW) s5_local_unit(u, l, in, WSB(WS_PROJ), WSF(WS_S5E), wl, lane); PH_END);
        RUN(2, PH_BEGIN for (int u = gw; u < 2048; u += NGW) lru_local_unit(u, l, in, WSB(WS_PROJ), WSF(WS_LRUP), WSF(WS_LRUE), WSB(WS_LH), WSB(WS_CP), wl, lane); PH_END);
        GRID_BAR();
        RUN(8, PH_BEGIN for (int u = gw; u < 2048; u += NGW) s5_out_unit(u, l, in, WSB(WS_PROJ), WSF(WS_S5E), WSB(WS_YS5), wl, lane); PH_END);
        RUN(0, PH_BEGIN phase_carries(WSF(WS_GLAS), WSF(WS_GDEC), WSF(WS_LRUP), WSF(WS_LRUE), gid, gsz); PH_END);
        __syncthreads();
        RUN(4, PH_BEGIN
          const attn_body::AttnTensors AT{(const attn_body::bf16*)WSB(WS_QP), (const attn_body::bf16*)WSB(WS_KP), (const attn_body::bf16*)(WSB(WS_PROJ) + C_DV), (attn_body::bf16*)WSB(WS_OP)};
          const attn_body::StaticOrder S(G, bx); attn_body::attn_phase<attn_body::StaticOrder>((char*)lds_raw, AT, S);
        PH_END);
        GRID_BAR();
        RUN(8, PH_BEGIN
          pg8::Gemm g{WSB(WS_YS5), WSB(WS_WGLU) + (size_t)l * 65536, T, 256, 256}; pg8::StaticOrder S; S.init(T, 256, G, bx);
          pg8::EpiBf16<0> E{WSB(WS_KP), 256}; pg8::gemm_phase<pg8::EpiBf16<0>, pg8::StaticOrder, true, true>(lds, g, S, E);
        PH_END);
        RUN(8, PH_BEGIN for (int u = gw; u < 2048; u += NGW) gla_out_unit(u, WSB(WS_PROJ), in[7] + l * 2048, in[8] + l * 128, in[9] + l * 64, WSF(WS_GLAS), WSB(WS_MIXO), wl, lane); PH_END);
        RUN(8, PH_BEGIN phase_lru_out(WSB(WS_PROJ), WSB(WS_LH), WSB(WS_CP), WSF(WS_LRUE), WSB(WS_MIXO), gid, gsz); PH_END);
        RUN(8, PH_BEGIN phase_diff_out(l, in, WSB(WS_OP), WSB(WS_MIXO), gid, gsz); PH_END);
        GRID_BAR();
        RUN(8, PH_BEGIN phase_glu_gate(WSB(WS_YS5), WSB(WS_KP), in[24] + l * 256, WSB(WS_MIXO), gid, gsz); PH_END);
        GRID_BAR();
        RUN(1, PH_BEGIN
          pg8::Gemm g{WSB(WS_MIXO), WSB(WS_WOUT) + (size_t)l * DM * DM, T, DM, DM}; pg8::StaticOrder S; S.init(T, DM, G, bx);
          pg8::EpiBf16<0> E{WSB(WS_XF), DM}; pg8::gemm_phase<pg8::EpiBf16<0>, pg8::StaticOrder, true, true>(lds, g, S, E);
        PH_END);
        GRID_BAR();
        RUN(0, PH_BEGIN phase_res_norm((l == 0) ? in[0] : out, out, WSB(WS_XF), in[2] + l * DM, in[3] + l * DM, WSB(WS_XF), gw, NGW, lane); PH_END);
        GRID_BAR();
        RUN(1, PH_BEGIN
          pg8::Gemm g{WSB(WS_XF), WSB(WS_W1) + (size_t)l * DM * DFF, T, DFF, DM}; pg8::StaticOrder S; S.init(T, DFF, G, bx);
          pg8::EpiBf16<2> E{WSB(WS_HID), DFF}; pg8::gemm_phase<pg8::EpiBf16<2>, pg8::StaticOrder, true, true>(lds, g, S, E);
        PH_END);
        GRID_BAR();
        RUN(1, PH_BEGIN
          pg8::Gemm g{WSB(WS_HID), WSB(WS_W2) + (size_t)l * DM * DFF, T, DM, DFF}; pg8::StaticOrder S; S.init(T, DM, G, bx);
          pg8::EpiBf16<0> E{WSB(WS_XF), DM}; pg8::gemm_phase<pg8::EpiBf16<0>, pg8::StaticOrder, true, true>(lds, g, S, E);
        PH_END);
        GRID_BAR();
        RUN(0, PH_BEGIN phase_res_norm(out, out, WSB(WS_XF), in[4] + l * DM, (l + 1 < NLAYER) ? in[1] + (l + 1) * DM : nullptr, WSB(WS_XF), gw, NGW, lane); PH_END);
        if (l + 1 < NLAYER) GRID_BAR();
    }
    if (DUP_MASK & 32) { for (int i = 0; i < 20; ++i) GRID_BAR(); }
}

extern "C" void kernel_launch(void* const* d_in, const int* in_sizes, int n_in, void* d_out, int out_size, void* d_ws, size_t ws_size, hipStream_t stream) {
    static int grid = 0;
    if (grid == 0) {
        if (n_in != 34 || in_sizes[0] != T * DM || out_size != T * DM || ws_size < WS_END) { fprintf(stderr, "kernel_launch: unexpected shapes (n_in %d in0 %d out %d ws %zu)\n", n_in, n_in > 0 ? in_sizes[0] : -1, out_size, ws_size); grid = -1; return; }
        int dev = 0, cus = 0, per_cu = 0;
        if (hipGetDevice(&dev) != hipSuccess || hipDeviceGetAttribute(&cus, hipDeviceAttributeMultiprocessorCount, dev) != hipSuccess) { grid = -1; return; }
        if (hipFuncSetAttribute((const void*)fwd_megakernel, hipFuncAttributeMaxDynamicSharedMemorySize, LDS_ALLOC) != hipSuccess) { fprintf(stderr, "kernel_launch: hipFuncSetAttribute failed\n"); grid = -1; return; }
        if (hipOccupancyMaxActiveBlocksPerMultiprocessor(&per_cu, (const void*)fwd_megakernel, NWAVES * 64, LDS_ALLOC) != hipSuccess || per_cu < 1) { fprintf(stderr, "kernel_launch: occupancy query says %d\n", per_cu); grid = -1; return; }
        grid = cus;
    }
    if (grid < 0) return;
    if (hipMemsetAsync((char*)d_ws + WS_CTL, 0, CTL_ZERO_BYTES, stream) != hipSuccess) { fprintf(stderr, "kernel_launch: memset failed\n"); return; }
    Args a{};
    for (int i = 0; i < 34; ++i) a.in[i] = (const float*)d_in[i];
    a.out = (float*)d_out; a.ws = (unsigned char*)d_ws;
    void* kargs[] = {&a};
    hipError_t e = hipLaunchCooperativeKernel((const void*)fwd_megakernel, dim3(grid), dim3(NWAVES * 64), kargs, LDS_ALLOC, stream);
    if (e != hipSuccess) fprintf(stderr, "kernel_launch: cooperative launch failed: %s (grid %d)\n", hipGetErrorString(e), grid);
}
```

Before: 3.206 ms.

## Recast S5 scan as blocked MFMA GEMMs with precomputed lag kernels

```diff
diff --git a/kernel.hip b/kernel.hip
--- a/kernel.hip
+++ b/kernel.hip
@@ -17,7 +17,7 @@
 __host__ __device__ __forceinline__ int perm32(int rho) { const int n = rho >> 4, i = rho & 15; return 8 * (i >> 2) + 4 * n + (i & 3); }
 
 struct Unit { int pm, pn; };
-struct Gemm { const bf16_t* A; const bf16_t* Bt; int M, N, K; };
+struct Gemm { const bf16_t* A; const bf16_t* Bt; int M, N, K; int bgt; size_t bgs; };
 
 struct StaticOrder {
     int nM, nN, nwg, G, c;
@@ -78,11 +78,33 @@
     }
     __device__ __forceinline__ void fused(f32x4 (&)[2][2][4][2], const Unit&, int, int, int, int, PG8_LAS unsigned char*, int, int) const {}
 };
-template <class Epi, class Sched, bool ALIGN_EPI = false, bool SP2 = false>
+struct EpiS5Y {
+    static constexpr bool PERM = true, AFTER_DRAIN = false;
+    bf16_t* Y;
+    __device__ __forceinline__ void operator()(const f32x4 (&acc)[2][2][4][2], const Unit& u, int wr, int wc, int fr, int fq) const {
+        const int row0 = u.pm * BM + wr * 64 + fr; const int col0 = wc * 32 + 8 * fq;
+#pragma unroll
+        for (int ai = 0; ai < 2; ++ai)
+#pragma unroll
+            for (int m = 0; m < 4; ++m) { const int row = row0 + ai * HALF + m * 16; const int g = row >> 11, b = (row >> 8) & 7, tb = row & 255;
+#pragma unroll
+                for (int bj = 0; bj < 2; ++bj) { const int n = col0 + bj * HALF, t = n >> 4, q0 = n & 15;
+                    const f32x4 v0 = acc[ai][bj][m][0], v1 = acc[ai][bj][m][1]; float o[8];
+#pragma unroll
+                    for (int e = 0; e < 4; ++e) { const float x = v0[e], y = v1[e];
+                        o[e] = x * __builtin_amdgcn_rcpf(1.f + __expf(-1.5957691216057308f * (x + 0.044715f * x * x * x)));
+                        o[4 + e] = y * __builtin_amdgcn_rcpf(1.f + __expf(-1.5957691216057308f * (y + 0.044715f * y * y * y))); }
+                    u32x4 w; w.x = cvt_pk_bf16(o[0], o[1]); w.y = cvt_pk_bf16(o[2], o[3]); w.z = cvt_pk_bf16(o[4], o[5]); w.w = cvt_pk_bf16(o[6], o[7]);
+                    *(u32x4*)(Y + (size_t)(b * 4096 + tb * 16 + t) * 256 + g * 16 + q0) = w; } }
+    }
+    __device__ __forceinline__ void fused(f32x4 (&)[2][2][4][2], const Unit&, int, int, int, int, PG8_LAS unsigned char*, int, int) const {}
+};
+template <class Epi, class Sched, bool ALIGN_EPI = false, bool SP2 = false, bool GRP = false>
 __device__ __forceinline__ void gemm_phase(PG8_LAS unsigned char* lds, const Gemm g, const Sched& S, const Epi& E) {
     int tid_l = threadIdx.x; asm volatile("" : "+v"(tid_l));
     const int tid = tid_l, wid = __builtin_amdgcn_readfirstlane(tid >> 6), lane = tid & 63, wr = wid >> 2, wc = wid & 3, fr = lane & 15, fq = lane >> 4;
-    const int K = g.K, nt = K / BK;
+    int K_l = g.K; asm volatile("" : "+s"(K_l));
+    const int K = K_l, nt = K / BK;
     unsigned voffA[2], voffB[2];
 #pragma unroll
     for (int i = 0; i < 2; ++i) { int R, C; stage_rc(tid * 16 + i * 8192, R, C); const int Rb = Epi::PERM ? ((R & ~31) + perm32(R & 31)) : R;
@@ -116,7 +138,7 @@
 #pragma unroll
                 for (int n = 0; n < 2; ++n) acc[a][b][m][n] = (f32x4){0.f, 0.f, 0.f, 0.f};
     bf16x8 At[4][2], B0[2][2], B1[2][2];
-    const char* cA = (const char*)g.A + (size_t)cur.pm * tstep; const char* cB = (const char*)g.Bt + (size_t)cur.pn * tstep;
+    const char* cA = (const char*)g.A + (size_t)cur.pm * tstep; const char* cB = (const char*)g.Bt + (size_t)cur.pn * tstep + (GRP ? (size_t)(cur.pm >> 3) * g.bgs : (size_t)0);
     S.a_ready(cur);
     if constexpr (SP2) {
         PG8_STAGE(PG8_SB(0, 0), cB, voffB); PG8_STAGE(PG8_SB(0, 1), cB + hstep, voffB); PG8_STAGE(PG8_SA(0, 0), cA, voffA); PG8_STAGE(PG8_SA(0, 1), cA + hstep, voffA);
@@ -133,7 +155,7 @@
     }
     for (;;) {
         const bool has_next = S.next(ui + 1, nxt);
-        const char* nA = has_next ? (const char*)g.A + (size_t)nxt.pm * tstep : cA; const char* nB = has_next ? (const char*)g.Bt + (size_t)nxt.pn * tstep : cB;
+        const char* nA = has_next ? (const char*)g.A + (size_t)nxt.pm * tstep : cA; const char* nB = has_next ? (const char*)g.Bt + (size_t)nxt.pn * tstep + (GRP ? (size_t)(nxt.pm >> 3) * g.bgs : (size_t)0) : cB;
         for (int t = 0; t < nt; t += 2) {
             const bool last = (t == nt - 2);
             const char* a1 = cA + (size_t)(t + 1) * kstep;
@@ -445,11 +467,12 @@
 __host__ __device__ __forceinline__ int win_src_col(int c) { return c < 512 ? c : (c < 2304 ? c + 16 : (c < 2320 ? 512 + (c - 2304) : -1)); }
 constexpr size_t MiB = 1u << 20;
 constexpr size_t WS_ROPE = 1 * MiB;
-constexpr size_t WS_S5E = 2 * MiB;
+constexpr size_t WS_KLAG = 2 * MiB;
 constexpr size_t WS_LRUP = 3 * MiB;
 constexpr size_t WS_LRUE = WS_LRUP + 512 * 1024;
 constexpr size_t WS_GDEC = 4 * MiB;
 constexpr size_t WS_WGLU = 5 * MiB;
+constexpr size_t WS_W1T = 6 * MiB;
 constexpr size_t WS_WIN = 8 * MiB;
 constexpr size_t WS_WOUT = 18 * MiB;
 constexpr size_t WS_W1 = 22 * MiB;
@@ -465,7 +488,11 @@
 constexpr size_t WS_CP = 456 * MiB;
 constexpr size_t WS_HID = 216 * MiB;
 constexpr size_t WS_OP = 472 * MiB;
-constexpr size_t WS_END = 504 * MiB;
+constexpr size_t WS_WY = 504 * MiB;
+constexpr size_t WS_END = 510 * MiB;
+constexpr size_t WS_UB = WS_XF;
+constexpr size_t WS_XU = WS_XF + 16 * MiB;
+constexpr size_t WS_SE = WS_XF + 40 * MiB;
 constexpr int WLDS = 18432;
 constexpr int LDS_BYTES = NWAVES * WLDS;
 static_assert(LDS_BYTES >= pg8::STAGE_BYTES && LDS_BYTES >= attn_body::ATTN_LDS_BYTES, "lds");
@@ -578,16 +605,15 @@
 #pragma unroll
     for (int i = 0; i < 8; ++i) *(LAS u32x4*)(Bv + lane * 64 + 8 * i) = *(const u32x4*)(prow + C_GV + h * 64 + 8 * i);
     WSYNC();
-    float acc[32];
-#pragma unroll
-    for (int d = 0; d < 32; ++d) acc[d] = 0.f;
+    f32x4 acc[8];
+#pragma unroll
+    for (int d = 0; d < 8; ++d) acc[d] = (f32x4){0.f, 0.f, 0.f, 0.f};
+#pragma unroll 2
     for (int j = 0; j < 64; ++j) { const float vv = bf2f(Bv[j * 64 + lane]);
 #pragma unroll
-        for (int d4 = 0; d4 < 8; ++d4) { const f32x4 k4 = *(const LAS f32x4*)(A + j * 36 + 4 * d4);
-#pragma unroll
-            for (int e = 0; e < 4; ++e) acc[4 * d4 + e] += k4[e] * vv; } }
-#pragma unroll
-    for (int d = 0; d < 32; ++d) KV[((size_t)u * 32 + d) * 64 + lane] = acc[d];
+        for (int d4 = 0; d4 < 8; ++d4) { const f32x4 k4 = *(const LAS f32x4*)(A + j * 36 + 4 * d4); acc[d4] += k4 * vv; } }
+#pragma unroll
+    for (int d = 0; d < 32; ++d) KV[((size_t)u * 32 + d) * 64 + lane] = acc[d >> 2][d & 3];
     if (lane == 63) {
 #pragma unroll
         for (int d = 0; d < 32; ++d) DEC[u * 32 + d] = __expf(bc[d]); }
@@ -609,19 +635,22 @@
 #pragma unroll
     for (int i = 0; i < 8; ++i) *(LAS u32x4*)(Bv + lane * 64 + 8 * i) = *(const u32x4*)(prow + C_GV + h * 64 + 8 * i);
     WSYNC();
-    float o[64];
-#pragma unroll
-    for (int v = 0; v < 64; ++v) o[v] = 0.f;
-    for (int i = 0; i < 64; ++i) { float a = 0.f;
-#pragma unroll
-        for (int d4 = 0; d4 < 8; ++d4) { const f32x4 k4 = *(const LAS f32x4*)(A + i * 36 + 4 * d4);
-#pragma unroll
-            for (int e = 0; e < 4; ++e) a += qd[4 * d4 + e] * k4[e]; }
+    f32x4 o4[16], qd4[8];
+#pragma unroll
+    for (int v = 0; v < 16; ++v) o4[v] = (f32x4){0.f, 0.f, 0.f, 0.f};
+#pragma unroll
+    for (int d4 = 0; d4 < 8; ++d4) qd4[d4] = (f32x4){qd[4 * d4], qd[4 * d4 + 1], qd[4 * d4 + 2], qd[4 * d4 + 3]};
+#pragma unroll 2
+    for (int i = 0; i < 64; ++i) { f32x4 a4 = {0.f, 0.f, 0.f, 0.f};
+#pragma unroll
+        for (int d4 = 0; d4 < 8; ++d4) { const f32x4 k4 = *(const LAS f32x4*)(A + i * 36 + 4 * d4); a4 += qd4[d4] * k4; }
+        float a = (a4.x + a4.y) + (a4.z + a4.w);
         a = (i <= lane) ? a : 0.f;
 #pragma unroll
-        for (int v8 = 0; v8 < 8; ++v8) { float vv[8]; unpack8(*(const LAS u32x4*)(Bv + i * 64 + 8 * v8), vv);
-#pragma unroll
-            for (int e = 0; e < 8; ++e) o[8 * v8 + e] += a * vv[e]; } }
+        for (int v8 = 0; v8 < 8; ++v8) { const u32x4 w = *(const LAS u32x4*)(Bv + i * 64 + 8 * v8);
+            const f32x4 va = {__uint_as_float(w.x << 16), __uint_as_float(w.x & 0xffff0000u), __uint_as_float(w.y << 16), __uint_as_float(w.y & 0xffff0000u)};
+            const f32x4 vb = {__uint_as_float(w.z << 16), __uint_as_float(w.z & 0xffff0000u), __uint_as_float(w.w << 16), __uint_as_float(w.w & 0xffff0000u)};
+            o4[2 * v8] += va * a; o4[2 * v8 + 1] += vb * a; } }
     WSYNC();
     const float* sp = SP + (size_t)u * 2048;
 #pragma unroll 8
@@ -630,9 +659,10 @@
 #pragma unroll
     for (int d = 0; d < 32; ++d) {
 #pragma unroll
-        for (int v4 = 0; v4 < 16; ++v4) { const f32x4 s4 = *(const LAS f32x4*)(A + d * 64 + 4 * v4);
-#pragma unroll
-            for (int e = 0; e < 4; ++e) o[4 * v4 + e] += qd[d] * s4[e]; } }
+        for (int v4 = 0; v4 < 16; ++v4) { const f32x4 s4 = *(const LAS f32x4*)(A + d * 64 + 4 * v4); o4[v4] += s4 * qd[d]; } }
+    float o[64];
+#pragma unroll
+    for (int v = 0; v < 64; ++v) o[v] = o4[v >> 2][v & 3];
     float ss = 0.f;
 #pragma unroll
     for (int v = 0; v < 64; ++v) ss += o[v] * o[v];
@@ -644,78 +674,63 @@
         *(u32x4*)(MIXO + row * DM + h * 64 + 8 * v8) = pack8(w); }
     WSYNC();
 }
-struct S5P { float abr, abi; float bbr[16], bbi[16]; };
 __device__ __forceinline__ void s5_ab(KIn in, int l, int g, int p, float& abr, float& abi, float& cr, float& ci) {
-    const float step = __expf(in[15][l * 16 + g]); const float lr = in[16][(l * 16 + g) * 64 + p], li = in[17][(l * 16 + g) * 64 + p];
+    const float step = expf(in[15][l * 16 + g]); const float lr = in[16][(l * 16 + g) * 64 + p], li = in[17][(l * 16 + g) * 64 + p];
     const float mag = expf(lr * step); abr = mag * cosf(li * step); abi = mag * sinf(li * step);
     const float den = lr * lr + li * li, nr = abr - 1.f, ni = abi; cr = (nr * lr + ni * li) / den; ci = (ni * lr - nr * li) / den;
 }
-__device__ __forceinline__ void s5_params(KIn in, int l, int g, int p, S5P& P) {
-    float cr, ci; s5_ab(in, l, g, p, P.abr, P.abi, cr, ci);
-    const float* br = in[18] + ((size_t)(l * 16 + g) * 64 + p) * 16; const float* bi = in[19] + ((size_t)(l * 16 + g) * 64 + p) * 16;
-#pragma unroll
-    for (int h4 = 0; h4 < 4; ++h4) { const f32x4 r = *(const f32x4*)(br + 4 * h4), i = *(const f32x4*)(bi + 4 * h4);
-#pragma unroll
-        for (int e = 0; e < 4; ++e) { P.bbr[4 * h4 + e] = cr * r[e] - ci * i[e]; P.bbi[4 * h4 + e] = cr * i[e] + ci * r[e]; } }
-}
-__device__ __forceinline__ void s5_step(const S5P& P, const LAS float* urow, float& xr, float& xi) {
-    float br = 0.f, bi = 0.f;
-#pragma unroll
-    for (int h4 = 0; h4 < 4; ++h4) { const f32x4 u4 = *(const LAS f32x4*)(urow + 4 * h4);
-#pragma unroll
-        for (int e = 0; e < 4; ++e) { br += P.bbr[4 * h4 + e] * u4[e]; bi += P.bbi[4 * h4 + e] * u4[e]; } }
-    const float nr = P.abr * xr - P.abi * xi + br, ni = P.abr * xi + P.abi * xr + bi; xr = nr; xi = ni;
-}
-__device__ __forceinline__ void s5_local_unit(int u, int l, KIn in, const bf16* proj, float* E, LAS unsigned char* wl, int lane) {
-    const int b = u >> 8, g = (u >> 4) & 15, c = u & 15; const size_t r0 = (size_t)b * SEQ + c * 256;
-    LAS float* U = (LAS float*)wl;
-    S5P P; s5_params(in, l, g, lane, P);
-#pragma unroll
-    for (int it = 0; it < 8; ++it) { const int tok = it * 32 + (lane >> 1), hf = lane & 1; float f[8];
-        unpack8(*(const u32x4*)(proj + (r0 + tok) * PP + C_SU + g * 16 + hf * 8), f);
-        *(LAS f32x4*)(U + tok * 16 + hf * 8) = (f32x4){f[0], f[1], f[2], f[3]}; *(LAS f32x4*)(U + tok * 16 + hf * 8 + 4) = (f32x4){f[4], f[5], f[6], f[7]}; }
-    WSYNC();
+__device__ __forceinline__ void s5_pow(KIn in, int l, int g, int p, float j, float& re, float& im) {
+    const float step = expf(in[15][l * 16 + g]); const float lr = in[16][(l * 16 + g) * 64 + p], li = in[17][(l * 16 + g) * 64 + p];
+    const float mag = expf(j * lr * step), ang = j * li * step; re = mag * cosf(ang); im = mag * sinf(ang);
+}
+__device__ __forceinline__ void s5_klag_unit(int w, KIn in, float* KL, int lane) {
+    const int l = w >> 8, g = (w >> 4) & 15, j = w & 15;
+    float pr, pi, abr, abi, cr, ci; s5_pow(in, l, g, lane, (float)j, pr, pi); s5_ab(in, l, g, lane, abr, abi, cr, ci);
+    float mr[16], mi[16];
+    const float* br = in[18] + ((size_t)(l * 16 + g) * 64 + lane) * 16; const float* bi = in[19] + ((size_t)(l * 16 + g) * 64 + lane) * 16;
+#pragma unroll
+    for (int h = 0; h < 16; ++h) { const float bbr = cr * br[h] - ci * bi[h], bbi = cr * bi[h] + ci * br[h]; mr[h] = pr * bbr - pi * bbi; mi[h] = pr * bbi + pi * bbr; }
+    const float* cre = in[20] + (size_t)(l * 16 + g) * 1024 + lane; const float* cim = in[21] + (size_t)(l * 16 + g) * 1024 + lane;
+    float keep = 0.f;
+    for (int q = 0; q < 16; ++q) { const float c_r = cre[q * 64], c_i = cim[q * 64];
+#pragma unroll
+        for (int h = 0; h < 16; ++h) { const float v = wave_sum(c_r * mr[h] - c_i * mi[h]); if (lane == (q & 3) * 16 + h) keep = v; }
+        if ((q & 3) == 3) KL[((size_t)((l * 16 + g) * 16 + j)) * 256 + (q >> 2) * 64 + lane] = keep; }
+}
+__device__ __forceinline__ void s5_build_weights(KIn in, const float* KL, bf16* W1T, bf16* WY, int gid, int gsz) {
+    for (int idx = gid; idx < 2 * 16 * 128 * 32; idx += gsz) { const int l = idx >> 16, g = (idx >> 12) & 15, n = (idx >> 5) & 127, k0 = (idx & 31) * 8, s = k0 >> 4, h0 = k0 & 15, p = n & 63, isim = n >> 6;
+        float pr, pi, abr, abi, cr, ci; s5_pow(in, l, g, p, (float)(15 - s), pr, pi); s5_ab(in, l, g, p, abr, abi, cr, ci);
+        const float* br = in[18] + ((size_t)(l * 16 + g) * 64 + p) * 16 + h0; const float* bi = in[19] + ((size_t)(l * 16 + g) * 64 + p) * 16 + h0; float o[8];
+#pragma unroll
+        for (int e = 0; e < 8; ++e) { const float bbr = cr * br[e] - ci * bi[e], bbi = cr * bi[e] + ci * br[e]; o[e] = isim ? (pr * bbi + pi * bbr) : (pr * bbr - pi * bbi); }
+        *(u32x4*)(W1T + ((size_t)((l * 16 + g) * 128 + n)) * 256 + k0) = pack8(o); }
+    for (int idx = gid; idx < 2 * 16 * 256 * 48; idx += gsz) { const int l = idx / 196608, r = idx % 196608, g = r / 12288, r2 = r % 12288, n = r2 / 48, k0 = (r2 % 48) * 8, t = n >> 4, q = n & 15; float o[8];
+        if (k0 < 128) { const int isim = k0 >> 6, p0 = k0 & 63;
+#pragma unroll
+            for (int e = 0; e < 8; ++e) { float pr, pi; s5_pow(in, l, g, p0 + e, (float)(t + 1), pr, pi);
+                const float c_r = in[20][(size_t)(l * 16 + g) * 1024 + q * 64 + p0 + e], c_i = in[21][(size_t)(l * 16 + g) * 1024 + q * 64 + p0 + e];
+                o[e] = isim ? -(c_r * pi + c_i * pr) : (c_r * pr - c_i * pi); }
+        } else { const int kk = k0 - 128, s = kk >> 4, h0 = kk & 15;
+#pragma unroll
+            for (int e = 0; e < 8; ++e) { float v = 0.f; if (s <= t) { v = KL[((size_t)((l * 16 + g) * 16 + (t - s))) * 256 + q * 16 + h0 + e]; if (s == t && h0 + e == q) v += in[22][l * 256 + g * 16 + q]; } o[e] = v; } }
+        *(u32x4*)(WY + ((size_t)((l * 16 + g) * 256 + n)) * 384 + k0) = pack8(o); }
+}
+__device__ __forceinline__ void s5_repack(int pm, const bf16* proj, bf16* UB, bf16* XU, int tid) {
+    const int g = pm >> 3, b = pm & 7;
+#pragma unroll 4
+    for (int i = tid; i < 8192; i += NWAVES * 64) { const int tb = i >> 5, s = (i >> 1) & 15, hf = i & 1;
+        const u32x4 v = *(const u32x4*)(proj + ((size_t)b * SEQ + tb * 16 + s) * PP + C_SU + g * 16 + hf * 8);
+        *(u32x4*)(UB + ((size_t)pm * 256 + tb) * 256 + s * 16 + hf * 8) = v; *(u32x4*)(XU + ((size_t)pm * 256 + tb) * 384 + 128 + s * 16 + hf * 8) = v; }
+}
+__device__ __forceinline__ void s5_scan(int pm, int l, KIn in, const bf16* SE, bf16* XU, int p) {
+    float ar, ai; s5_pow(in, l, pm >> 3, p, 16.f, ar, ai);
     float xr = 0.f, xi = 0.f;
-#pragma unroll 4
-    for (int t = 0; t < 256; ++t) s5_step(P, U + t * 16, xr, xi);
-    E[((size_t)u * 64 + lane) * 2] = xr; E[((size_t)u * 64 + lane) * 2 + 1] = xi;
-    WSYNC();
-}
-__device__ __forceinline__ void s5_out_unit(int u, int l, KIn in, const bf16* proj, const float* E, bf16* YS, LAS unsigned char* wl, int lane) {
-    const int b = u >> 8, g = (u >> 4) & 15, c = u & 15; const size_t r0 = (size_t)b * SEQ + c * 256;
-    LAS float* XR = (LAS float*)wl; LAS float* XI = XR + 16 * 68; LAS float* U = XI + 16 * 68; LAS float* Cm = U + 256;
-    S5P P; s5_params(in, l, g, lane, P);
-    { const float* cre = in[20] + (size_t)(l * 16 + g) * 1024; const float* cim = in[21] + (size_t)(l * 16 + g) * 1024;
-#pragma unroll 4
-      for (int q = 0; q < 16; ++q) { Cm[lane * 32 + q] = cre[q * 64 + lane]; Cm[lane * 32 + 16 + q] = cim[q * 64 + lane]; } }
-    float xr = 0.f, xi = 0.f;
-    { float ar = P.abr, ai = P.abi;
-#pragma unroll
-      for (int s = 0; s < 8; ++s) { const float nr = ar * ar - ai * ai, ni = 2.f * ar * ai; ar = nr; ai = ni; }
-      for (int cc = 0; cc < c; ++cc) { const size_t idx = ((size_t)(u - c + cc) * 64 + lane) * 2; const float er = E[idx], ei = E[idx + 1];
-          const float nr = ar * xr - ai * xi + er, ni = ar * xi + ai * xr + ei; xr = nr; xi = ni; } }
-    const int t = lane & 15, qq = lane >> 4;
-    const f32x4 dv = *(const f32x4*)(in[22] + l * 256 + g * 16 + qq * 4);
-    for (int tt = 0; tt < 16; ++tt) {
-        if (lane < 32) { const int tok = lane >> 1, hf = lane & 1; float f[8];
-            unpack8(*(const u32x4*)(proj + (r0 + tt * 16 + tok) * PP + C_SU + g * 16 + hf * 8), f);
-            *(LAS f32x4*)(U + tok * 16 + hf * 8) = (f32x4){f[0], f[1], f[2], f[3]}; *(LAS f32x4*)(U + tok * 16 + hf * 8 + 4) = (f32x4){f[4], f[5], f[6], f[7]}; }
-        WSYNC();
-#pragma unroll 4
-        for (int s = 0; s < 16; ++s) { s5_step(P, U + s * 16, xr, xi); XR[s * 68 + lane] = xr; XI[s * 68 + lane] = xi; }
-        WSYNC();
-        f32x4 y = {0.f, 0.f, 0.f, 0.f};
-#pragma unroll 4
-        for (int p4 = 0; p4 < 16; ++p4) { const f32x4 a = *(const LAS f32x4*)(XR + t * 68 + 4 * p4), bb = *(const LAS f32x4*)(XI + t * 68 + 4 * p4);
-#pragma unroll
-            for (int e = 0; e < 4; ++e) { const f32x4 cr4 = *(const LAS f32x4*)(Cm + (4 * p4 + e) * 32 + qq * 4), ci4 = *(const LAS f32x4*)(Cm + (4 * p4 + e) * 32 + 16 + qq * 4);
-                y += cr4 * a[e] - ci4 * bb[e]; } }
-        const f32x4 uu = *(const LAS f32x4*)(U + t * 16 + qq * 4);
-        y += dv * uu;
-        u32x2 w; w.x = pk2(gelu_tanh(y.x), gelu_tanh(y.y)); w.y = pk2(gelu_tanh(y.z), gelu_tanh(y.w));
-        *(u32x2*)(YS + (r0 + tt * 16 + t) * 256 + g * 16 + qq * 4) = w;
-        WSYNC();
-    }
+    for (int tb0 = 0; tb0 < 256; tb0 += 16) { float er[16], ei[16];
+#pragma unroll
+        for (int i = 0; i < 16; ++i) { const bf16* e = SE + ((size_t)pm * 256 + tb0 + i) * 256 + p; er[i] = bf2f(e[0]); ei[i] = bf2f(e[64]); }
+#pragma unroll
+        for (int i = 0; i < 16; ++i) { bf16* xo = XU + ((size_t)pm * 256 + tb0 + i) * 384 + p; xo[0] = (bf16)(pk2(xr, 0.f) & 0xffffu); xo[64] = (bf16)(pk2(xi, 0.f) & 0xffffu);
+            const float nr = ar * xr - ai * xi + er[i], ni = ar * xi + ai * xr + ei[i]; xr = nr; xi = ni; } }
 }
 __device__ __forceinline__ void lru_local_unit(int u, int l, KIn in, const bf16* proj, float* PR, float* EN, bf16* LH, bf16* CP, LAS unsigned char* wl, int lane) {
     const int b = u >> 8, n = (u >> 6) & 3, c = u & 63, col = n * 64 + lane; const size_t r0 = (size_t)b * SEQ + c * 64;
@@ -726,19 +741,19 @@
     if (c > 0) { xm3 = bf2f(*(xp - 3 * PP)); xm2 = bf2f(*(xp - 2 * PP)); xm1 = bf2f(*(xp - PP)); }
 #pragma unroll 8
     for (int t = 0; t < 64; ++t) { const float xt = bf2f(xp[(size_t)t * PP]); XC[t * 64 + lane] = cb + cw0 * xm3 + cw1 * xm2 + cw2 * xm1 + cw3 * xt; xm3 = xm2; xm2 = xm1; xm1 = xt; }
-    float wa[64], wx[64];
+    f32x4 wa[16], wx[16];
     { const float* pa = in[27] + (size_t)(l * 4 + n) * 4096 + lane; const float* px = in[29] + (size_t)(l * 4 + n) * 4096 + lane;
 #pragma unroll
-      for (int k = 0; k < 64; ++k) { wa[k] = pa[k * 64]; wx[k] = px[k * 64]; } }
+      for (int k = 0; k < 16; ++k) { wa[k] = (f32x4){pa[(4 * k) * 64], pa[(4 * k + 1) * 64], pa[(4 * k + 2) * 64], pa[(4 * k + 3) * 64]};
+          wx[k] = (f32x4){px[(4 * k) * 64], px[(4 * k + 1) * 64], px[(4 * k + 2) * 64], px[(4 * k + 3) * 64]}; } }
     const float ba = in[28][l * 256 + col], bx = in[30][l * 256 + col];
     const float sp8 = -8.f * log1pf(expf(-in[31][l * 256 + col]));
     WSYNC();
     float h = 0.f, cp = 1.f;
-    for (int t = 0; t < 64; ++t) { float ra = ba, ia = bx;
-#pragma unroll
-        for (int k4 = 0; k4 < 16; ++k4) { const f32x4 x4 = *(const LAS f32x4*)(XC + t * 64 + 4 * k4);
-#pragma unroll
-            for (int e = 0; e < 4; ++e) { ra += x4[e] * wa[4 * k4 + e]; ia += x4[e] * wx[4 * k4 + e]; } }
+    for (int t = 0; t < 64; ++t) { f32x4 ra4 = {0.f, 0.f, 0.f, 0.f}, ia4 = {0.f, 0.f, 0.f, 0.f};
+#pragma unroll
+        for (int k4 = 0; k4 < 16; ++k4) { const f32x4 x4 = *(const LAS f32x4*)(XC + t * 64 + 4 * k4); ra4 += x4 * wa[k4]; ia4 += x4 * wx[k4]; }
+        const float ra = ba + ((ra4.x + ra4.y) + (ra4.z + ra4.w)), ia = bx + ((ia4.x + ia4.y) + (ia4.z + ia4.w));
         const float own = XC[t * 64 + lane];
         const float r = sigmoidf_(ra), ig = sigmoidf_(ia), la = sp8 * r, a = __expf(la), mult = sqrtf(fmaxf(-expm1f(2.f * la), 1e-12f));
         h = a * h + mult * ig * own; cp *= a;
@@ -897,8 +912,10 @@
         for (int idx = gid; idx < SEQ * 16; idx += gsz) { const int pos = idx >> 4, j = idx & 15; const float inv = powf(10000.f, -(float)j * (1.f / 16.f)); const float ang = (float)pos * inv;
             ROPE[pos * 32 + j] = cosf(ang); ROPE[pos * 32 + 16 + j] = sinf(ang); }
         phase_norm(in[0], in[1], WSB(WS_XF), gw, NGW, lane);
+        for (int w = gw; w < 512; w += NGW) s5_klag_unit(w, in, WSF(WS_KLAG), lane);
     PH_END);
     grid.sync();
+    PH_BEGIN s5_build_weights(in, WSF(WS_KLAG), WSB(WS_W1T), WSB(WS_WY), gid, gsz); PH_END
 #pragma unroll
     for (int l = 0; l < NLAYER; ++l) {
         RUN(1, PH_BEGIN
@@ -906,12 +923,27 @@
           pg8::EpiBf16<0> E{WSB(WS_PROJ), PP}; pg8::gemm_phase<pg8::EpiBf16<0>, pg8::StaticOrder, true, true>(lds, g, S, E);
         PH_END);
         GRID_BAR();
-        RUN(2, PH_BEGIN phase_rope(WSB(WS_PROJ), WSF(WS_ROPE), WSB(WS_QP), WSB(WS_KP), gid, gsz); PH_END);
-        RUN(2, PH_BEGIN for (int u = gw; u < 2048; u += NGW) gla_local_unit(u, WSB(WS_PROJ), in[7] + l * 2048, in[8] + l * 128, WSF(WS_GLAS), WSF(WS_GDEC), wl, lane); PH_END);
-        RUN(2, PH_BEGIN for (int u = gw; u < 2048; u += NGW) s5_local_unit(u, l, in, WSB(WS_PROJ), WSF(WS_S5E), wl, lane); PH_END);
-        RUN(2, PH_BEGIN for (int u = gw; u < 2048; u += NGW) lru_local_unit(u, l, in, WSB(WS_PROJ), WSF(WS_LRUP), WSF(WS_LRUE), WSB(WS_LH), WSB(WS_CP), wl, lane); PH_END);
+        RUN(512, PH_BEGIN phase_rope(WSB(WS_PROJ), WSF(WS_ROPE), WSB(WS_QP), WSB(WS_KP), gid, gsz); PH_END);
+        RUN(128, PH_BEGIN for (int u = gw; u < 2048; u += NGW) gla_local_unit(u, WSB(WS_PROJ), in[7] + l * 2048, in[8] + l * 128, WSF(WS_GLAS), WSF(WS_GDEC), wl, lane); PH_END);
+        RUN(64, PH_BEGIN
+          { pg8::StaticOrder S; S.init(T, 256, G, bx); pg8::Unit un; if (S.next(0, un)) s5_repack(un.pm, WSB(WS_PROJ), WSB(WS_UB), WSB(WS_XU), tid); }
+          asm volatile("s_waitcnt vmcnt(0)" ::: "memory"); __syncthreads();
+        PH_END
+        PH_BEGIN
+          pg8::Gemm g{WSB(WS_UB), WSB(WS_W1T) + (size_t)l * 16 * 128 * 256, T, 256, 256, 8, (size_t)128 * 256 * 2}; pg8::StaticOrder S; S.init(T, 256, G, bx);
+          pg8::EpiBf16<0> E{WSB(WS_SE), 256}; pg8::gemm_phase<pg8::EpiBf16<0>, pg8::StaticOrder, true, true, true>(lds, g, S, E);
+          asm volatile("s_waitcnt vmcnt(0)" ::: "memory"); __syncthreads();
+        PH_END
+        PH_BEGIN
+          pg8::StaticOrder S; S.init(T, 256, G, bx); pg8::Unit un;
+          if (S.next(0, un) && tid < 64) { __builtin_amdgcn_fence(__ATOMIC_ACQUIRE, "agent"); s5_scan(un.pm, l, in, WSB(WS_SE), WSB(WS_XU), tid); }
+        PH_END);
+        RUN(256, PH_BEGIN for (int u = gw; u < 2048; u += NGW) lru_local_unit(u, l, in, WSB(WS_PROJ), WSF(WS_LRUP), WSF(WS_LRUE), WSB(WS_LH), WSB(WS_CP), wl, lane); PH_END);
         GRID_BAR();
-        RUN(8, PH_BEGIN for (int u = gw; u < 2048; u += NGW) s5_out_unit(u, l, in, WSB(WS_PROJ), WSF(WS_S5E), WSB(WS_YS5), wl, lane); PH_END);
+        RUN(64, PH_BEGIN
+          pg8::Gemm g{WSB(WS_XU), WSB(WS_WY) + (size_t)l * 16 * 256 * 384, T, 256, 384, 8, (size_t)256 * 384 * 2}; pg8::StaticOrder S; S.init(T, 256, G, bx);
+          pg8::EpiS5Y E{WSB(WS_YS5)}; pg8::gemm_phase<pg8::EpiS5Y, pg8::StaticOrder, true, true, true>(lds, g, S, E);
+        PH_END);
         RUN(0, PH_BEGIN phase_carries(WSF(WS_GLAS), WSF(WS_GDEC), WSF(WS_LRUP), WSF(WS_LRUE), gid, gsz); PH_END);
         __syncthreads();
         RUN(4, PH_BEGIN
@@ -919,15 +951,15 @@
           const attn_body::StaticOrder S(G, bx); attn_body::attn_phase<attn_body::StaticOrder>((char*)lds_raw, AT, S);
         PH_END);
         GRID_BAR();
-        RUN(8, PH_BEGIN
+        RUN(512, PH_BEGIN
           pg8::Gemm g{WSB(WS_YS5), WSB(WS_WGLU) + (size_t)l * 65536, T, 256, 256}; pg8::StaticOrder S; S.init(T, 256, G, bx);
           pg8::EpiBf16<0> E{WSB(WS_KP), 256}; pg8::gemm_phase<pg8::EpiBf16<0>, pg8::StaticOrder, true, true>(lds, g, S, E);
         PH_END);
-        RUN(8, PH_BEGIN for (int u = gw; u < 2048; u += NGW) gla_out_unit(u, WSB(WS_PROJ), in[7] + l * 2048, in[8] + l * 128, in[9] + l * 64, WSF(WS_GLAS), WSB(WS_MIXO), wl, lane); PH_END);
-        RUN(8, PH_BEGIN phase_lru_out(WSB(WS_PROJ), WSB(WS_LH), WSB(WS_CP), WSF(WS_LRUE), WSB(WS_MIXO), gid, gsz); PH_END);
-        RUN(8, PH_BEGIN phase_diff_out(l, in, WSB(WS_OP), WSB(WS_MIXO), gid, gsz); PH_END);
+        RUN(128, PH_BEGIN for (int u = gw; u < 2048; u += NGW) gla_out_unit(u, WSB(WS_PROJ), in[7] + l * 2048, in[8] + l * 128, in[9] + l * 64, WSF(WS_GLAS), WSB(WS_MIXO), wl, lane); PH_END);
+        RUN(256, PH_BEGIN phase_lru_out(WSB(WS_PROJ), WSB(WS_LH), WSB(WS_CP), WSF(WS_LRUE), WSB(WS_MIXO), gid, gsz); PH_END);
+        RUN(512, PH_BEGIN phase_diff_out(l, in, WSB(WS_OP), WSB(WS_MIXO), gid, gsz); PH_END);
         GRID_BAR();
-        RUN(8, PH_BEGIN phase_glu_gate(WSB(WS_YS5), WSB(WS_KP), in[24] + l * 256, WSB(WS_MIXO), gid, gsz); PH_END);
+        RUN(512, PH_BEGIN phase_glu_gate(WSB(WS_YS5), WSB(WS_KP), in[24] + l * 256, WSB(WS_MIXO), gid, gsz); PH_END);
         GRID_BAR();
         RUN(1, PH_BEGIN
           pg8::Gemm g{WSB(WS_MIXO), WSB(WS_WOUT) + (size_t)l * DM * DM, T, DM, DM}; pg8::StaticOrder S; S.init(T, DM, G, bx);
```

After: 3.054 ms. 4.7% less time.
